# Kernel optimization log

Measured on AMD Instinct MI355X. Metric: run time of the kernel, lower is better.

## Reference

```python
"""One inference step (DEPTH layers) of a hybrid parallel-head-group decoder serving a prompt group and a sample group with the same weights.

Layer: h = RMSNorm(x); z = h @ w_in (single combined input projection whose columns are partitioned into
  [pool u | pool gate | conv GLU value | conv GLU gate | conv gate | memory query | memory gate]);
  head group A: causal multi-scale mean pooling (windows 2/4/8/16 over 4 channel groups, cumulative-sum form) minus token,
                per-group linear map, per-channel scale, times SiLU gate;
  head group B: Conformer convolution module (GLU -> causal depthwise conv width 31 -> LayerNorm over channels -> swish -> pointwise),
                times SiLU gate;
  head group C: 4-head cross-attention into 256 memory tokens, times SiLU gate;
  y = x + concat(A, B, C) @ w_out.  Final RMSNorm after the stack.

Inputs: x_prompt (BATCH, SEQ, D_MODEL), mem_prompt (BATCH, N_MEM, D_MODEL), x_sample (DEC_BATCH, DEC_SEQ, D_MODEL),
  cache_mem_k / cache_mem_v (DEPTH, DEC_BATCH, N_MEM, N_XHEADS, XHEAD_DIM),
  state_pool (DEPTH, DEC_BATCH, POOL_STATE, D_POOL)  last 15 pooling-branch input rows,
  state_conv (DEPTH, DEC_BATCH, CONV_STATE, D_CONV)  last 30 depthwise-conv input rows, then weights (leading DEPTH axis).
Output tuple:
  y_prompt (BATCH, SEQ, D_MODEL), y_sample (DEC_BATCH, DEC_SEQ, D_MODEL),
  mem_k_prompt, mem_v_prompt (DEPTH, BATCH, N_MEM, N_XHEADS, XHEAD_DIM),
  pool_state_prompt (DEPTH, BATCH, POOL_STATE, D_POOL), conv_state_prompt (DEPTH, BATCH, CONV_STATE, D_CONV),
  pool_state_sample (DEPTH, DEC_BATCH, POOL_STATE, D_POOL), conv_state_sample (DEPTH, DEC_BATCH, CONV_STATE, D_CONV).
"""
import jax, jax.numpy as jnp
from jax import lax
import numpy as np

D_MODEL = 4096
BATCH = 4
SEQ = 2048
DEPTH = 1
DEC_BATCH = 128
DEC_SEQ = 4
PAST_LEN = 16384

N_MEM = 256
D_POOL = 3 * D_MODEL // 8
D_CONV = 3 * D_MODEL // 8
D_XATTN = D_MODEL - D_POOL - D_CONV
N_XHEADS = 4
XHEAD_DIM = D_XATTN // N_XHEADS
POOL_WINDOWS = (2, 4, 8, 16)
N_POOL_GROUPS = len(POOL_WINDOWS)
POOL_GROUP = D_POOL // N_POOL_GROUPS
POOL_STATE = max(POOL_WINDOWS) - 1
CONV_WIDTH = 31
CONV_STATE = CONV_WIDTH - 1
D_IN = 2 * D_POOL + 3 * D_CONV + 2 * D_XATTN
EPS = 1e-6


def rmsnorm(x, g):
    xf = x.astype(jnp.float32)
    y = xf * lax.rsqrt(jnp.mean(xf * xf, axis=-1, keepdims=True) + EPS) * g.astype(jnp.float32)
    return y.astype(x.dtype)


def layernorm(x, g, b):
    xf = x.astype(jnp.float32)
    mu = jnp.mean(xf, axis=-1, keepdims=True)
    var = jnp.mean(jnp.square(xf - mu), axis=-1, keepdims=True)
    y = (xf - mu) * lax.rsqrt(var + EPS) * g.astype(jnp.float32) + b.astype(jnp.float32)
    return y.astype(x.dtype)


def memory_kv(mem, mem_norm_g, w_mem_k, w_mem_v):
    h = rmsnorm(mem, mem_norm_g)
    b = mem.shape[0]
    k = (h @ w_mem_k).reshape(b, N_MEM, N_XHEADS, XHEAD_DIM)
    v = (h @ w_mem_v).reshape(b, N_MEM, N_XHEADS, XHEAD_DIM)
    return k, v


def pool_mix(u, state, start_pos, w_pool, pool_scale):
    b, t, _ = u.shape
    ext = jnp.concatenate([state.astype(u.dtype), u], axis=1).astype(jnp.float32)
    cs = jnp.pad(jnp.cumsum(ext, axis=1), ((0, 0), (1, 0), (0, 0)))
    end = cs[:, POOL_STATE + 1:POOL_STATE + 1 + t]
    pos = start_pos + jnp.arange(t, dtype=jnp.int32)
    means = []
    for gi, w in enumerate(POOL_WINDOWS):
        lo_c, hi_c = gi * POOL_GROUP, (gi + 1) * POOL_GROUP
        lo = cs[:, POOL_STATE + 1 - w:POOL_STATE + 1 - w + t, lo_c:hi_c]
        cnt = jnp.minimum(w, pos + 1).astype(jnp.float32)[None, :, None]
        means.append((end[..., lo_c:hi_c] - lo) / cnt)
    pooled = jnp.concatenate(means, axis=-1) - ext[:, POOL_STATE:]
    mixed = jnp.einsum('btgc,gcd->btgd', pooled.reshape(b, t, N_POOL_GROUPS, POOL_GROUP),
                       w_pool.astype(jnp.float32)).reshape(b, t, D_POOL)
    mixed = mixed * pool_scale.astype(jnp.float32)
    return mixed.astype(u.dtype), ext[:, -POOL_STATE:].astype(u.dtype)


def conv_module(a, state, w_dw, b_dw, ln_g, ln_b, w_pw):
    ext = jnp.concatenate([state.astype(a.dtype), a], axis=1)
    y = lax.conv_general_dilated(ext, w_dw.astype(a.dtype)[:, None, :], window_strides=(1,), padding='VALID',
                                 dimension_numbers=('NWC', 'WIO', 'NWC'), feature_group_count=D_CONV)
    y = y + b_dw
    y = layernorm(y, ln_g, ln_b)
    y = jax.nn.silu(y) @ w_pw
    return y, ext[:, -CONV_STATE:]


def memory_attention(q, k, v):
    s = jnp.einsum('bthe,bmhe->bhtm', q.astype(jnp.float32), k.astype(jnp.float32)) * (XHEAD_DIM ** -0.5)
    p = jax.nn.softmax(s, axis=-1)
    o = jnp.einsum('bhtm,bmhe->bthe', p, v.astype(jnp.float32))
    b, t = q.shape[0], q.shape[1]
    return o.reshape(b, t, D_XATTN).astype(q.dtype)


def hybrid_layer(x, mem_k, mem_v, pool_state, conv_state, start_pos, norm_g, w_in, w_pool, pool_scale,
                 w_dw, b_dw, conv_ln_g, conv_ln_b, w_pw, w_out):
    b, t, _ = x.shape
    h = rmsnorm(x, norm_g)
    z = h @ w_in
    splits = np.cumsum([D_POOL, D_POOL, D_CONV, D_CONV, D_CONV, D_XATTN]).tolist()
    u_a, gate_a, glu_val, glu_gate, gate_b, q, gate_c = jnp.split(z, splits, axis=-1)
    o_a, new_pool = pool_mix(u_a, pool_state, start_pos, w_pool, pool_scale)
    o_a = o_a * jax.nn.silu(gate_a)
    a = glu_val * jax.nn.sigmoid(glu_gate)
    o_b, new_conv = conv_module(a, conv_state, w_dw, b_dw, conv_ln_g, conv_ln_b, w_pw)
    o_b = o_b * jax.nn.silu(gate_b)
    o_c = memory_attention(q.reshape(b, t, N_XHEADS, XHEAD_DIM), mem_k, mem_v) * jax.nn.silu(gate_c)
    y = x + jnp.concatenate([o_a, o_b, o_c], axis=-1) @ w_out
    return y, new_pool, new_conv


def setup_inputs(seed: int = 0) -> dict:
    key = jax.random.key(seed)
    ks = jax.random.split(key, 24)
    f32 = jnp.float32
    nrm = lambda k, shape, scale: jax.random.normal(k, shape, f32) * scale
    return {
        "x_prompt": nrm(ks[0], (BATCH, SEQ, D_MODEL), 1.0),
        "mem_prompt": nrm(ks[1], (BATCH, N_MEM, D_MODEL), 1.0),
        "x_sample": nrm(ks[2], (DEC_BATCH, DEC_SEQ, D_MODEL), 1.0),
        "cache_mem_k": nrm(ks[3], (DEPTH, DEC_BATCH, N_MEM, N_XHEADS, XHEAD_DIM), 1.0),
        "cache_mem_v": nrm(ks[4], (DEPTH, DEC_BATCH, N_MEM, N_XHEADS, XHEAD_DIM), 1.0),
        "state_pool": nrm(ks[5], (DEPTH, DEC_BATCH, POOL_STATE, D_POOL), 1.0),
        "state_conv": nrm(ks[6], (DEPTH, DEC_BATCH, CONV_STATE, D_CONV), 0.5),
        "norm_g": 1.0 + nrm(ks[7], (DEPTH, D_MODEL), 0.02),
        "mem_norm_g": 1.0 + nrm(ks[8], (DEPTH, D_MODEL), 0.02),
        "w_in": nrm(ks[9], (DEPTH, D_MODEL, D_IN), D_MODEL ** -0.5),
        "w_mem_k": nrm(ks[10], (DEPTH, D_MODEL, D_XATTN), D_MODEL ** -0.5),
        "w_mem_v": nrm(ks[11], (DEPTH, D_MODEL, D_XATTN), D_MODEL ** -0.5),
        "w_pool": nrm(ks[12], (DEPTH, N_POOL_GROUPS, POOL_GROUP, POOL_GROUP), POOL_GROUP ** -0.5),
        "pool_scale": 1.0 + nrm(ks[13], (DEPTH, D_POOL), 0.02),
        "w_dw": nrm(ks[14], (DEPTH, CONV_WIDTH, D_CONV), CONV_WIDTH ** -0.5),
        "b_dw": nrm(ks[15], (DEPTH, D_CONV), 0.01),
        "conv_ln_g": 1.0 + nrm(ks[16], (DEPTH, D_CONV), 0.02),
        "conv_ln_b": nrm(ks[17], (DEPTH, D_CONV), 0.01),
        "w_pw": nrm(ks[18], (DEPTH, D_CONV, D_CONV), D_CONV ** -0.5),
        "w_out": nrm(ks[19], (DEPTH, D_MODEL, D_MODEL), D_MODEL ** -0.5),
        "final_norm_g": 1.0 + nrm(ks[20], (D_MODEL,), 0.02),
    }


def reference(x_prompt, mem_prompt, x_sample, cache_mem_k, cache_mem_v, state_pool, state_conv,
              norm_g, mem_norm_g, w_in, w_mem_k, w_mem_v, w_pool, pool_scale, w_dw, b_dw,
              conv_ln_g, conv_ln_b, w_pw, w_out, final_norm_g):
    hp, hs = x_prompt, x_sample
    mk_p, mv_p, pool_p, conv_p, pool_s, conv_s = [], [], [], [], [], []
    for l in range(DEPTH):
        k_p, v_p = memory_kv(mem_prompt, mem_norm_g[l], w_mem_k[l], w_mem_v[l])
        zero_pool = jnp.zeros((BATCH, POOL_STATE, D_POOL), hp.dtype)
        zero_conv = jnp.zeros((BATCH, CONV_STATE, D_CONV), hp.dtype)
        hp, np_p, nc_p = hybrid_layer(hp, k_p, v_p, zero_pool, zero_conv, 0, norm_g[l], w_in[l], w_pool[l],
                                      pool_scale[l], w_dw[l], b_dw[l], conv_ln_g[l], conv_ln_b[l], w_pw[l], w_out[l])
        hs, np_s, nc_s = hybrid_layer(hs, cache_mem_k[l], cache_mem_v[l], state_pool[l], state_conv[l], PAST_LEN,
                                      norm_g[l], w_in[l], w_pool[l], pool_scale[l], w_dw[l], b_dw[l],
                                      conv_ln_g[l], conv_ln_b[l], w_pw[l], w_out[l])
        mk_p.append(k_p)
        mv_p.append(v_p)
        pool_p.append(np_p)
        conv_p.append(nc_p)
        pool_s.append(np_s)
        conv_s.append(nc_s)
    y_prompt = rmsnorm(hp, final_norm_g)
    y_sample = rmsnorm(hs, final_norm_g)
    return (y_prompt, y_sample, jnp.stack(mk_p), jnp.stack(mv_p), jnp.stack(pool_p), jnp.stack(conv_p),
            jnp.stack(pool_s), jnp.stack(conv_s))
```

## Files before the change

kernel.hip:

```cpp
#include <hip/hip_runtime.h>
#include <cstdio>
#include <cstdint>

#define LAS __attribute__((address_space(3)))
#define GAS __attribute__((address_space(1)))
typedef unsigned short bf16_t;
typedef short bf16x8 __attribute__((ext_vector_type(8)));
typedef float f32x4 __attribute__((ext_vector_type(4)));
typedef float f32x2 __attribute__((ext_vector_type(2)));
typedef unsigned u32x4 __attribute__((ext_vector_type(4)));
typedef unsigned u32x2 __attribute__((ext_vector_type(2)));
typedef GAS unsigned gu32;

constexpr int DM = 4096, NB = 4, SEQ = 2048, DB = 128, DS = 4, NMEM = 256;
constexpr int DPOOL = 1536, DCONV = 1536, DX = 1024, NH = 4, HD = 256, PGRP = 384, DIN = 9728;
constexpr int MP = NB * SEQ, MS = DB * DS, MT = MP + MS, MM = NB * NMEM;
constexpr int PSTATE = 15, CSTATE = 30, CW = 31;
constexpr float EPS = 1e-6f;

constexpr size_t O_Y = 0;
constexpr size_t O_MK = (size_t)MT * DM;
constexpr size_t O_MV = O_MK + (size_t)MM * DX;
constexpr size_t O_PSP = O_MV + (size_t)MM * DX;
constexpr size_t O_CSP = O_PSP + (size_t)NB * PSTATE * DPOOL;
constexpr size_t O_PSS = O_CSP + (size_t)NB * CSTATE * DCONV;
constexpr size_t O_CSS = O_PSS + (size_t)DB * PSTATE * DPOOL;
constexpr size_t O_END = O_CSS + (size_t)DB * CSTATE * DCONV;

constexpr size_t MiB = 1u << 20;
constexpr size_t WS_CTL = 0, CTL_BYTES = 1 * MiB;
constexpr size_t WS_WOUT = 1 * MiB;
constexpr size_t WS_WPW = WS_WOUT + 32 * MiB;
constexpr size_t WS_WPOOL = WS_WPW + 5 * MiB;
constexpr size_t WS_WPOOLF = WS_WPOOL + 2 * MiB;
constexpr size_t WS_U = WS_WPOOLF + 2 * MiB;
constexpr size_t WS_SGA = WS_U + 26 * MiB;
constexpr size_t WS_A = WS_SGA + 26 * MiB;
constexpr size_t WS_SGB = WS_A + 26 * MiB;
constexpr size_t WS_Q = WS_SGB + 26 * MiB;
constexpr size_t WS_SGC = WS_Q + 17 * MiB;
constexpr size_t WS_KP = WS_SGC + 17 * MiB;
constexpr size_t WS_VPT = WS_KP + 2 * MiB;
constexpr size_t WS_POOLED = WS_VPT + 2 * MiB;
constexpr size_t WS_CACT = WS_POOLED + 26 * MiB;
constexpr size_t WS_CAT = WS_CACT + 26 * MiB;
constexpr size_t WS_SLAB = WS_CAT + 68 * MiB;
constexpr size_t WS_ROWSS = WS_SLAB + 64 * MiB;
constexpr size_t WS_YH = WS_ROWSS + 2 * MiB;
constexpr size_t WS_HM = WS_YH + 64 * MiB;
constexpr size_t WS_H = WS_HM + 8 * MiB;
constexpr size_t WS_WKV = WS_H + 68 * MiB;
constexpr size_t WS_WIN = WS_WKV + 16 * MiB;
constexpr size_t WS_END = WS_WIN + 76 * MiB;
constexpr int CW_BAR = 4096;
constexpr int CW_QREADY = 8192;
constexpr size_t CTL_ZERO_BYTES = 40 * 1024;
static_assert((CW_QREADY + 64) * 4 <= (int)CTL_ZERO_BYTES && (CW_BAR + 3456 + 64) * 4 <= (int)CTL_ZERO_BYTES, "ctl");

constexpr int RING_BYTES = 131072;
constexpr int LDS_BYTES = 163840;
constexpr int LDSCTL_OFF = LDS_BYTES - 1024;
constexpr int NWAVES = 8, NTHR = 512;

#define RLX_AGENT __ATOMIC_RELAXED, __HIP_MEMORY_SCOPE_AGENT
#define LDS_WAIT() asm volatile("s_waitcnt lgkmcnt(0)" ::: "memory")
#define VM_WAIT() asm volatile("s_waitcnt vmcnt(0)" ::: "memory")

__device__ __forceinline__ unsigned cvt_pk_bf16(float lo, float hi) { unsigned r; asm volatile("v_cvt_pk_bf16_f32 %0, %1, %2" : "=v"(r) : "v"(lo), "v"(hi)); return r; }
__device__ __forceinline__ float bf_lo(unsigned w) { return __uint_as_float(w << 16); }
__device__ __forceinline__ float bf_hi(unsigned w) { return __uint_as_float(w & 0xffff0000u); }
__device__ __forceinline__ float fast_sigmoid(float x) { return __builtin_amdgcn_rcpf(1.0f + __builtin_amdgcn_exp2f(-1.44269504089f * x)); }
__device__ __forceinline__ float fast_silu(float x) { return x * fast_sigmoid(x); }
__device__ __forceinline__ float wave_reduce32(float (&v)[32], int lane) {
#pragma unroll
    for (int s = 0; s < 5; ++s) { const int half = 16 >> s; const bool up = (lane >> s) & 1;
#pragma unroll
        for (int i = 0; i < half; ++i) { const float keep = up ? v[i + half] : v[i], send = up ? v[i] : v[i + half]; v[i] = keep + __shfl_xor(send, 1 << s); } }
    return v[0] + __shfl_xor(v[0], 32);
}
template <class T> __device__ __forceinline__ T ldg_nt(const void* ubase, unsigned boff) { return __builtin_nontemporal_load((const GAS T*)((const char*)ubase + boff)); }
template <class T> __device__ __forceinline__ T ldg(const void* ubase, unsigned boff) { return *(const GAS T*)((const char*)ubase + boff); }
__device__ __forceinline__ float wave_sum(float v) {
#pragma unroll
    for (int o = 1; o < 64; o <<= 1) v += __shfl_xor(v, o);
    return v;
}

__device__ __forceinline__ int fresh_tid() { int t = threadIdx.x; asm volatile("" : "+v"(t)); return t; }

#define XB_TMO      128
#define XB_XCNT(j)  (256  + 64 * (j))
#define XB_XSUB(j)  (1280 + 64 * (j))
#define XB_XGEN(j)  (2304 + 64 * (j))
#define XB_TOP      3328
#define XB_TOPGEN   3392
#define XCD_BAR_WORDS 3456
#define XB_SPIN_CAP (1u << 18)
__device__ __forceinline__ unsigned xb_ld(unsigned* p)              { return __hip_atomic_load(p, __ATOMIC_RELAXED, __HIP_MEMORY_SCOPE_AGENT); }
__device__ __forceinline__ unsigned xb_add(unsigned* p, unsigned v) { return __hip_atomic_fetch_add(p, v, __ATOMIC_RELAXED, __HIP_MEMORY_SCOPE_AGENT); }
__device__ __forceinline__ unsigned xb_xcc_id() { return (unsigned)__builtin_amdgcn_s_getreg((3 << 11) | 20) & 0xFu; }
#define XB_SPIN(cond, bar) do { unsigned _sp = 0; while (cond) { __builtin_amdgcn_s_sleep(1); \
    if ((++_sp & 255u) == 0u) { if (xb_ld(&(bar)[XB_TMO])) break; if (_sp > XB_SPIN_CAP) { atomicAdd(&(bar)[XB_TMO], 1u); break; } } } } while (0)
struct XcdBarrier { unsigned* bar; unsigned x; volatile LAS unsigned* st; };
__device__ __forceinline__ XcdBarrier xcd_barrier_post(unsigned* bar, volatile LAS unsigned* st) {
    XcdBarrier b; b.bar = bar; b.x = xb_xcc_id(); b.st = st;
    if (threadIdx.x == 0) (void)xb_add(&bar[XB_XCNT(b.x)], 1u);
    return b;
}
__device__ __forceinline__ void xcd_barrier_complete(unsigned* bar, unsigned x, unsigned& nloc, unsigned& nx) {
    const unsigned G = gridDim.x * gridDim.y * gridDim.z;
    unsigned sum, cnt, mine, sp = 0u;
    for (;;) {
        sum = 0u; cnt = 0u; mine = 0u;
#pragma unroll
        for (unsigned j = 0; j < 16; ++j) { const unsigned c = xb_ld(&bar[XB_XCNT(j)]); sum += c; cnt += (c > 0u) ? 1u : 0u; mine = (j == x) ? c : mine; }
        if (sum == G) break;
        __builtin_amdgcn_s_sleep(1);
        if ((++sp & 255u) == 0u) { if (xb_ld(&bar[XB_TMO])) break; if (sp > XB_SPIN_CAP) { atomicAdd(&bar[XB_TMO], 1u); break; } }
    }
    nloc = mine > 0u ? mine : 1u; nx = cnt > 0u ? cnt : 1u;
}
__device__ __forceinline__ void xcd_barrier(const XcdBarrier& b) {
    asm volatile("s_waitcnt vmcnt(0)" ::: "memory");
    __syncthreads();
    if (threadIdx.x == 0) {
        unsigned* bar = b.bar;
        __builtin_amdgcn_s_waitcnt(0);
        unsigned nloc = b.st[0], nx = b.st[1];
        if (nloc == 0u) { xcd_barrier_complete(bar, b.x, nloc, nx); b.st[0] = nloc; b.st[1] = nx; }
        const unsigned old = xb_add(&bar[XB_XSUB(b.x)], 1u);
        const unsigned gen = old / nloc;
        if (old + 1u == (gen + 1u) * nloc) {
            __builtin_amdgcn_fence(__ATOMIC_RELEASE, "agent");
            asm volatile("s_waitcnt vmcnt(0)" ::: "memory");
            const unsigned og = xb_add(&bar[XB_TOP], 1u);
            const unsigned tg = og / nx;
            if (og + 1u == (tg + 1u) * nx) xb_add(&bar[XB_TOPGEN], 1u);
            else XB_SPIN(xb_ld(&bar[XB_TOPGEN]) == tg, bar);
            __builtin_amdgcn_fence(__ATOMIC_ACQUIRE, "agent");
            xb_add(&bar[XB_XGEN(b.x)], 1u);
            asm volatile("s_waitcnt vmcnt(0)" ::: "memory");
        } else {
            XB_SPIN(xb_ld(&bar[XB_XGEN(b.x)]) == gen, bar);
            __builtin_amdgcn_fence(__ATOMIC_ACQUIRE, "agent");
            asm volatile("s_waitcnt vmcnt(0)" ::: "memory");
        }
    }
    __syncthreads();
}

namespace pg8 {
constexpr int BM = 256, BK = 64, HALF = 128, HTB = HALF * BK * 2, STAGE_BYTES = 8 * HTB, NXCD = 8, WGM = 8;
__host__ __device__ __forceinline__ int lds_byte(int r, int c) { const int st = (r >> 4) * 2 + (c >> 5), rr = r & 15, cc = c & 31, ob = rr * 64 + cc * 2; return st * 1024 + (ob ^ (((ob >> 9) & 1) << 5)); }
__host__ __device__ __forceinline__ void stage_rc(int b, int& R, int& C) { const int st = b / 1024, sb = b % 1024, swz = sb ^ (((sb >> 9) & 1) << 5); R = (st >> 1) * 16 + swz / 64; C = (st & 1) * 32 + (swz % 64) / 2; }
__host__ __device__ __forceinline__ int perm32(int rho) { const int n = rho >> 4, i = rho & 15; return 8 * (i >> 2) + 4 * n + (i & 3); }

struct Unit { const char* A; const char* B; int pm, pn, kind, nt; };

__device__ __forceinline__ void tile_order(int L, int nM, int nN, int& pm, int& pn) {
    const int nwg = nM * nN; int wgid = L;
    { const int q = nwg / NXCD, r = nwg % NXCD, xcd = wgid % NXCD, off = wgid / NXCD; wgid = (xcd < r ? xcd * (q + 1) : r * (q + 1) + (xcd - r) * q) + off; }
    const int nig = WGM * nN, gid = wgid / nig, fm = gid * WGM, gsz = (nM - fm) < WGM ? (nM - fm) : WGM;
    pm = fm + ((wgid % nig) % gsz); pn = (wgid % nig) / gsz;
}

template <class Epi, class Sched, bool ALIGN_EPI, bool SP2>
__device__ __forceinline__ void gemm_phase(LAS unsigned char* lds, const int pitchA, const int pitchB, const Sched& S, const Epi& E) {
    const int tid = fresh_tid(), wid = __builtin_amdgcn_readfirstlane(tid >> 6), lane = tid & 63, wr = wid >> 2, wc = wid & 3, fr = lane & 15, fq = lane >> 4;
    unsigned voffA[2], voffB[2];
#pragma unroll
    for (int i = 0; i < 2; ++i) { int R, C; stage_rc(tid * 16 + i * 8192, R, C); const int Rb = (R & ~31) + perm32(R & 31);
        voffA[i] = (unsigned)(R * pitchA + C) * 2u; voffB[i] = (unsigned)(Rb * pitchB + C) * 2u; }
    const size_t kstep = (size_t)(BK * 2);
    const size_t hstepA = (size_t)HALF * pitchA * 2, hstepB = (size_t)HALF * pitchB * 2;
    const unsigned ldsw = (unsigned)wid * 1024u;
    const int aoff = lds_byte(wr * 64 + fr, fq * 8), boff = lds_byte(wc * 32 + fr, fq * 8);
#define PG8_SA(b, h) (((b) * 2 + (h)) * HTB)
#define PG8_SB(b, h) ((4 + (b) * 2 + (h)) * HTB)
#define PG8_STAGE(bufoff, gbase, voff) do { _Pragma("unroll") for (int _i = 0; _i < 2; ++_i) \
        __builtin_amdgcn_global_load_lds((const unsigned*)((const char*)(gbase) + (voff)[_i]), (LAS unsigned*)(lds + (bufoff) + ldsw + _i * 8192), 16, 0, 0); } while (0)
#define PG8_LDA(dst, b, h) do { _Pragma("unroll") for (int m = 0; m < 4; ++m) _Pragma("unroll") for (int k = 0; k < 2; ++k) dst[m][k] = *(const LAS bf16x8*)(lds + PG8_SA(b, h) + aoff + m * 2048 + k * 1024); } while (0)
#define PG8_LDB(dst, b, h) do { _Pragma("unroll") for (int n = 0; n < 2; ++n) _Pragma("unroll") for (int k = 0; k < 2; ++k) dst[n][k] = *(const LAS bf16x8*)(lds + PG8_SB(b, h) + boff + n * 2048 + k * 1024); } while (0)
#define PG8_MMA(ai, bj, At, Bt) do { __builtin_amdgcn_s_setprio(1); _Pragma("unroll") for (int m = 0; m < 4; ++m) _Pragma("unroll") for (int n = 0; n < 2; ++n) _Pragma("unroll") for (int k = 0; k < 2; ++k) \
        acc[ai][bj][m][n] = __builtin_amdgcn_mfma_f32_16x16x32_bf16(Bt[n][k], At[m][k], acc[ai][bj][m][n], 0, 0, 0); __builtin_amdgcn_s_setprio(0); } while (0)
#define PG8_WAIT_V(n) asm volatile("s_waitcnt vmcnt(" #n ")" ::: "memory")
#define PG8_WAIT_L(n) asm volatile("s_waitcnt lgkmcnt(" #n ")" ::: "memory")
#define PG8_BAR __builtin_amdgcn_s_barrier()
#define PG8_SCHED __builtin_amdgcn_sched_barrier(0)
    Unit cur, nxt; int ui = 0;
    if (!S.next(0, cur)) return;
    f32x4 acc[2][2][4][2];
#pragma unroll
    for (int a = 0; a < 2; ++a)
#pragma unroll
        for (int b = 0; b < 2; ++b)
#pragma unroll
            for (int m = 0; m < 4; ++m)
#pragma unroll
                for (int n = 0; n < 2; ++n) acc[a][b][m][n] = (f32x4){0.f, 0.f, 0.f, 0.f};
    bf16x8 At[4][2], B0[2][2], B1[2][2];
    const char* cA = cur.A; const char* cB = cur.B;
    if constexpr (SP2) {
        PG8_STAGE(PG8_SB(0, 0), cB, voffB); PG8_STAGE(PG8_SB(0, 1), cB + hstepB, voffB); PG8_STAGE(PG8_SA(0, 0), cA, voffA); PG8_STAGE(PG8_SA(0, 1), cA + hstepA, voffA);
        if (wr == 1) PG8_BAR;
        PG8_WAIT_V(2); PG8_BAR;
        PG8_STAGE(PG8_SB(1, 0), cB + kstep, voffB); PG8_STAGE(PG8_SA(1, 0), cA + kstep, voffA); PG8_STAGE(PG8_SB(1, 1), cB + hstepB + kstep, voffB);
        PG8_WAIT_V(6); PG8_BAR;
    } else {
        PG8_STAGE(PG8_SB(0, 0), cB, voffB); PG8_STAGE(PG8_SA(0, 0), cA, voffA); PG8_STAGE(PG8_SB(0, 1), cB + hstepB, voffB); PG8_STAGE(PG8_SA(0, 1), cA + hstepA, voffA);
        if (wr == 1) PG8_BAR;
        PG8_WAIT_V(4); PG8_BAR;
        PG8_STAGE(PG8_SB(1, 0), cB + kstep, voffB); PG8_STAGE(PG8_SA(1, 0), cA + kstep, voffA); PG8_STAGE(PG8_SB(1, 1), cB + hstepB + kstep, voffB);
        PG8_WAIT_V(6); PG8_BAR;
    }
    for (;;) {
        const bool has_next = S.next(ui + 1, nxt);
        const char* nA = has_next ? nxt.A : cA; const char* nB = has_next ? nxt.B : cB;
        const int nt = cur.nt;
#pragma unroll 1
        for (int t = 0; t < nt; t += 2) {
            const bool last = (t == nt - 2);
            const char* a1 = cA + (size_t)(t + 1) * kstep;
            const char* a2 = last ? nA : cA + (size_t)(t + 2) * kstep; const char* b2 = last ? nB : cB + (size_t)(t + 2) * kstep;
            const char* a3 = a2 + kstep; const char* b3 = b2 + kstep;
            if constexpr (SP2) {
            PG8_LDB(B0, 0, 0); PG8_LDB(B1, 0, 1); PG8_SCHED; PG8_LDA(At, 0, 0); PG8_STAGE(PG8_SA(1, 1), a1 + hstepA, voffA);
            PG8_WAIT_V(8); PG8_WAIT_L(0); PG8_BAR; PG8_MMA(0, 0, At, B0); PG8_MMA(0, 1, At, B1); PG8_BAR; PG8_SCHED;
            PG8_LDA(At, 0, 1); PG8_STAGE(PG8_SB(0, 0), b2, voffB); PG8_STAGE(PG8_SB(0, 1), b2 + hstepB, voffB); PG8_STAGE(PG8_SA(0, 0), a2, voffA);
            PG8_WAIT_V(8); PG8_WAIT_L(0); PG8_BAR; PG8_MMA(1, 0, At, B0); PG8_MMA(1, 1, At, B1); PG8_BAR; PG8_SCHED;
            PG8_LDB(B0, 1, 0); PG8_LDB(B1, 1, 1); PG8_SCHED; PG8_LDA(At, 1, 0); PG8_STAGE(PG8_SA(0, 1), a2 + hstepA, voffA);
            PG8_WAIT_V(8); PG8_WAIT_L(0); PG8_BAR; PG8_MMA(0, 0, At, B0); PG8_MMA(0, 1, At, B1); PG8_BAR; PG8_SCHED;
            PG8_LDA(At, 1, 1); PG8_STAGE(PG8_SB(1, 0), b3, voffB); PG8_STAGE(PG8_SB(1, 1), b3 + hstepB, voffB); PG8_STAGE(PG8_SA(1, 0), a3, voffA);
            PG8_WAIT_V(8); PG8_WAIT_L(0); PG8_BAR; PG8_MMA(1, 0, At, B0); PG8_MMA(1, 1, At, B1); PG8_BAR; PG8_SCHED;
            } else {
            PG8_LDB(B0, 0, 0); PG8_SCHED; PG8_LDA(At, 0, 0); PG8_STAGE(PG8_SA(1, 1), a1 + hstepA, voffA);
            PG8_WAIT_L(8); PG8_BAR; PG8_WAIT_L(0); PG8_MMA(0, 0, At, B0); PG8_BAR; PG8_SCHED;
            PG8_LDB(B1, 0, 1); PG8_STAGE(PG8_SB(0, 0), b2, voffB);
            PG8_BAR; PG8_WAIT_L(0); PG8_MMA(0, 1, At, B1); PG8_BAR;
            PG8_LDA(At, 0, 1); PG8_STAGE(PG8_SA(0, 0), a2, voffA);
            PG8_BAR; PG8_WAIT_L(0); PG8_MMA(1, 0, At, B0); PG8_BAR; PG8_SCHED;
            PG8_STAGE(PG8_SB(0, 1), b2 + hstepB, voffB);
            PG8_WAIT_V(6); PG8_BAR; PG8_MMA(1, 1, At, B1); PG8_BAR;
            PG8_LDB(B0, 1, 0); PG8_SCHED; PG8_LDA(At, 1, 0); PG8_STAGE(PG8_SA(0, 1), a2 + hstepA, voffA);
            PG8_WAIT_L(8); PG8_BAR; PG8_WAIT_L(0); PG8_MMA(0, 0, At, B0); PG8_BAR; PG8_SCHED;
            PG8_LDB(B1, 1, 1); PG8_STAGE(PG8_SB(1, 0), b3, voffB);
            PG8_BAR; PG8_WAIT_L(0); PG8_MMA(0, 1, At, B1); PG8_BAR;
            PG8_LDA(At, 1, 1); PG8_STAGE(PG8_SA(1, 0), a3, voffA);
            PG8_BAR; PG8_WAIT_L(0); PG8_MMA(1, 0, At, B0); PG8_BAR; PG8_SCHED;
            PG8_STAGE(PG8_SB(1, 1), b3 + hstepB, voffB);
            PG8_WAIT_V(6); PG8_BAR; PG8_MMA(1, 1, At, B1); PG8_BAR;
            }
        }
        if constexpr (ALIGN_EPI) { if (wr == 0) PG8_BAR; }
        E(acc, cur, wr, wc, fr, fq);
        if (!has_next) break;
#pragma unroll
        for (int a = 0; a < 2; ++a)
#pragma unroll
            for (int b = 0; b < 2; ++b)
#pragma unroll
                for (int m = 0; m < 4; ++m)
#pragma unroll
                    for (int n = 0; n < 2; ++n) acc[a][b][m][n] = (f32x4){0.f, 0.f, 0.f, 0.f};
        cur = nxt; cA = nA; cB = nB; ++ui;
        if constexpr (ALIGN_EPI) { if (wr == 1) PG8_BAR; }
    }
    PG8_WAIT_V(0);
    if constexpr (!ALIGN_EPI) { if (wr == 0) PG8_BAR; }
    PG8_BAR;
#undef PG8_SA
#undef PG8_SB
#undef PG8_STAGE
#undef PG8_LDA
#undef PG8_LDB
#undef PG8_MMA
#undef PG8_WAIT_V
#undef PG8_WAIT_L
#undef PG8_BAR
#undef PG8_SCHED
}
}
using pg8::Unit;

struct Args { const float* in[21]; float* out; unsigned char* ws; };
struct Frame {
    LAS unsigned char* lds;
    int tid, lane, wave, vcu, G;
    const float* in[21]; float* out; unsigned char* ws;
};
typedef const __attribute__((address_space(4))) Args KArgs;
__device__ __forceinline__ Frame make_frame(LAS unsigned char* lds) {
    Frame F; F.lds = lds;
    F.tid = fresh_tid(); F.lane = F.tid & 63; F.wave = __builtin_amdgcn_readfirstlane(F.tid >> 6);
    F.G = gridDim.x; { const int bx = blockIdx.x; F.vcu = (F.G % 8 == 0) ? (bx % 8) * (F.G / 8) + bx / 8 : bx; }
    KArgs* ka = (KArgs*)__builtin_amdgcn_kernarg_segment_ptr(); asm volatile("" : "+s"(ka));
#pragma unroll
    for (int i = 0; i < 21; ++i) F.in[i] = ka->in[i];
    F.out = ka->out; F.ws = ka->ws;
    return F;
}
#define WSP(T, off) ((T*)(F.ws + (off)))

__device__ __forceinline__ void p0_transpose_item(const float* Wsrc  , int ldw, bf16_t* dst  , int ldt, LAS float* scr, int lane) {
    const int r = lane >> 4, c4 = lane & 15;
    f32x4 v[16];
#pragma unroll
    for (int i = 0; i < 16; ++i) v[i] = __builtin_nontemporal_load((const GAS f32x4*)(Wsrc + (size_t)(4 * i + r) * ldw + 4 * c4));
#pragma unroll
    for (int i = 0; i < 16; ++i) { LAS float* s = scr + (4 * i + r) * 65 + 4 * c4; s[0] = v[i].x; s[1] = v[i].y; s[2] = v[i].z; s[3] = v[i].w; }
    LDS_WAIT(); asm volatile("" ::: "memory");
    const int c = lane & 7;
#pragma unroll
    for (int j = 0; j < 8; ++j) { const int n = (lane >> 3) + 8 * j; const LAS float* s = scr + (8 * c) * 65 + n;
        u32x4 o; o.x = cvt_pk_bf16(s[0 * 65], s[1 * 65]); o.y = cvt_pk_bf16(s[2 * 65], s[3 * 65]); o.z = cvt_pk_bf16(s[4 * 65], s[5 * 65]); o.w = cvt_pk_bf16(s[6 * 65], s[7 * 65]);
        *(GAS u32x4*)(dst + (size_t)n * ldt + 8 * c) = o; }
    LDS_WAIT(); asm volatile("" ::: "memory");
}
__device__ __forceinline__ void rms_row_to_bf16(const float* xrow, const float* g, bf16_t* orow, int lane) {
    const GAS f32x4* xr = (const GAS f32x4*)xrow + lane;
    f32x4 v[16], gv[16]; float s = 0.f;
    const GAS f32x4* gr = (const GAS f32x4*)g + lane;
#pragma unroll
    for (int j = 0; j < 16; ++j) v[j] = __builtin_nontemporal_load(xr + 64 * j);
#pragma unroll
    for (int j = 0; j < 16; ++j) gv[j] = gr[64 * j];
#pragma unroll
    for (int j = 0; j < 16; ++j) s += (v[j].x * v[j].x + v[j].y * v[j].y) + (v[j].z * v[j].z + v[j].w * v[j].w);
    const float rstd = 1.0f / sqrtf(wave_sum(s) * (1.0f / DM) + EPS);
    GAS u32x2* o8 = (GAS u32x2*)orow + lane;
#pragma unroll
    for (int j = 0; j < 16; ++j) { const f32x4 gg = gv[j]; u32x2 w; w.x = cvt_pk_bf16(v[j].x * rstd * gg.x, v[j].y * rstd * gg.y); w.y = cvt_pk_bf16(v[j].z * rstd * gg.z, v[j].w * rstd * gg.w); o8[64 * j] = w; }
}
__device__ __forceinline__ int win_src_col(int np) { const int t = np >> 8, i = np & 255; return (t >= 12 && t < 24) ? ((i < 128) ? 3072 + 128 * (t - 12) + i : 4608 + 128 * (t - 12) + (i - 128)) : np; }

constexpr int I_IN = 64 * 152, I_KV = 64 * 16, I_OUT = 64 * 64, I_PW = 24 * 24, I_PL = 6 * 6;
constexpr int NITEMS_EARLY = I_IN + 2 * I_KV, NITEMS = NITEMS_EARLY + I_OUT + I_PW + 4 * I_PL;
__device__ __forceinline__ void p0_items(Frame& F, int first, int last, int gw, int NGW) {
    LAS float* scr = (LAS float*)(F.lds + F.wave * 16640);
    bf16_t* WIN = WSP(bf16_t, WS_WIN); bf16_t* WKV = WSP(bf16_t, WS_WKV); bf16_t* WOUT = WSP(bf16_t, WS_WOUT); bf16_t* WPW = WSP(bf16_t, WS_WPW); bf16_t* WPOOL = WSP(bf16_t, WS_WPOOL);
    for (int it = first + gw; it < last; it += NGW) {
        int r = it; const float* src; bf16_t* dst; int ldw, ldt;
        if (r < I_IN) { const int kb = r / 152, nb = r % 152; src = F.in[9] + (size_t)(64 * kb) * DIN + win_src_col(64 * nb); ldw = DIN; dst = WIN + (size_t)(64 * nb) * DM + 64 * kb; ldt = DM; }
        else if ((r -= I_IN) < I_KV) { const int kb = r / 16, nb = r % 16; src = F.in[10] + (size_t)(64 * kb) * DX + 64 * nb; ldw = DX; dst = WKV + (size_t)(64 * nb) * DM + 64 * kb; ldt = DM; }
        else if ((r -= I_KV) < I_KV) { const int kb = r / 16, nb = r % 16; src = F.in[11] + (size_t)(64 * kb) * DX + 64 * nb; ldw = DX; dst = WKV + (size_t)(1024 + 64 * nb) * DM + 64 * kb; ldt = DM; }
        else if ((r -= I_KV) < I_OUT) { const int kb = r / 64, nb = r % 64; src = F.in[19] + (size_t)(64 * kb) * DM + 64 * nb; ldw = DM; dst = WOUT + (size_t)(64 * nb) * DM + 64 * kb; ldt = DM; }
        else if ((r -= I_OUT) < I_PW) { const int kb = r / 24, nb = r % 24; src = F.in[18] + (size_t)(64 * kb) * DCONV + 64 * nb; ldw = DCONV; dst = WPW + (size_t)(64 * nb) * DCONV + 64 * kb; ldt = DCONV; }
        else { r -= I_PW; const int g = r / I_PL, q = r % I_PL, kb = q / 6, nb = q % 6;
            src = F.in[12] + (size_t)g * PGRP * PGRP + (size_t)(64 * kb) * PGRP + 64 * nb; ldw = PGRP; dst = WPOOL + (size_t)g * 512 * PGRP + (size_t)(64 * nb) * PGRP + 64 * kb; ldt = PGRP; }
        p0_transpose_item(src, ldw, dst, ldt, scr, F.lane);
    }
}
__device__ __forceinline__ void p0_pool_pad(Frame& F, int gt, int NGT) {
    bf16_t* WPOOL = WSP(bf16_t, WS_WPOOL);
    for (int i = gt; i < 4 * 6144; i += NGT) { const int g = i / 6144, q = i % 6144; *(GAS u32x4*)(WPOOL + (size_t)g * 512 * PGRP + (size_t)384 * PGRP + (size_t)q * 8) = (u32x4){0u, 0u, 0u, 0u}; }
}
__device__ __forceinline__ void p0_pool_frag(Frame& F, int gt, int NGT) {
    bf16_t* WF = WSP(bf16_t, WS_WPOOLF);
    for (int i = gt; i < 4 * 24 * 12 * 64; i += NGT) { const int l = i & 63, blk = i >> 6, ks = blk % 12, nt = (blk / 12) % 24, g = blk / 288;
        const float* src = F.in[12] + (size_t)g * PGRP * PGRP + (size_t)(32 * ks + 8 * (l >> 4)) * PGRP + 16 * nt + (l & 15);
        float v[8];
#pragma unroll
        for (int e = 0; e < 8; ++e) v[e] = *(const GAS float*)(src + (size_t)e * PGRP);
        *(GAS u32x4*)(WF + (size_t)i * 8) = (u32x4){cvt_pk_bf16(v[0], v[1]), cvt_pk_bf16(v[2], v[3]), cvt_pk_bf16(v[4], v[5]), cvt_pk_bf16(v[6], v[7])}; }
}
__device__ __forceinline__ void p0_prologue(Frame& F, bool all_weights) {
    const int gw = F.vcu * NWAVES + F.wave, NGW = F.G * NWAVES;
    p0_items(F, 0, all_weights ? NITEMS : NITEMS_EARLY, gw, NGW);
    if (all_weights) { p0_pool_pad(F, F.vcu * NTHR + F.tid, F.G * NTHR); p0_pool_frag(F, F.vcu * NTHR + F.tid, F.G * NTHR); }
    bf16_t* H = WSP(bf16_t, WS_H); bf16_t* HM = WSP(bf16_t, WS_HM);
    for (int m = gw; m < MT + MM; m += NGW) {
        if (m < MP) rms_row_to_bf16(F.in[0] + (size_t)m * DM, F.in[7], H + (size_t)m * DM, F.lane);
        else if (m < MT) rms_row_to_bf16(F.in[2] + (size_t)(m - MP) * DM, F.in[7], H + (size_t)m * DM, F.lane);
        else rms_row_to_bf16(F.in[1] + (size_t)(m - MT) * DM, F.in[8], HM + (size_t)(m - MT) * DM, F.lane);
    }
}

constexpr int G1_NM = MT / 256, G1_NN = DIN / 256, G1_IN = G1_NM * G1_NN, G1_ALL = G1_IN + 48;
constexpr size_t TSTEP4K = (size_t)256 * DM * 2;
constexpr int G1_SPECIAL = 16, G1_PROMPT = (MP / 256) * G1_NN, G1_S2 = 60;
struct Sched1 {
    int G, c; const char *H, *HM, *WIN, *WKV;
    __device__ __forceinline__ bool next(int i, Unit& u) const {
        int L = i * G + c; if (L >= G1_ALL) return false;
        u.nt = DM / 64; u.kind = 0;
        if (L < G1_SPECIAL) { u.pm = MP / 256 + (L >> 3); u.pn = 30 + (L & 7); u.kind = 4; }
        else if ((L -= G1_SPECIAL) < G1_PROMPT) { int pm, pn; pg8::tile_order(L, MP / 256, G1_NN, pm, pn); u.pm = pm; u.pn = pn; }
        else if ((L -= G1_PROMPT) < G1_S2) { u.pm = MP / 256 + L / 30; u.pn = L % 30; }
        else { const int r = L - G1_S2, t = r >> 4, pm = (r >> 2) & 3, pn = r & 3; u.pm = pm; u.pn = pn; u.kind = 1 + t;
            if (t == 0) { u.A = HM + (size_t)pm * TSTEP4K; u.B = WKV + (size_t)pn * TSTEP4K; }
            else if (t == 1) { u.A = HM + (size_t)pm * TSTEP4K; u.B = WKV + (size_t)(4 + pn) * TSTEP4K; }
            else { u.A = WKV + (size_t)(4 + pm) * TSTEP4K; u.B = HM + (size_t)pn * TSTEP4K; }
            return true; }
        u.A = H + (size_t)u.pm * TSTEP4K; u.B = WIN + (size_t)u.pn * TSTEP4K;
        return true;
    }
};
struct Epi1 {
    bf16_t *U, *SGA, *A, *SGB, *Q, *SGC, *KP, *VPT; float *outK, *outV; unsigned* qready;
    __device__ __forceinline__ void operator()(const f32x4 (&acc)[2][2][4][2], const Unit& u, int wr, int wc, int fr, int fq) const {
        const int row0 = u.pm * 256 + wr * 64 + fr, cl = wc * 32 + 8 * fq;
        if (u.kind == 0 || u.kind == 4) {
            const int pn = u.pn;
            if (pn >= 12 && pn < 24) {
                bf16_t* base = A + (size_t)row0 * DCONV + (pn - 12) * 128 + cl;
#pragma unroll
                for (int ai = 0; ai < 2; ++ai)
#pragma unroll
                    for (int m = 0; m < 4; ++m) { const f32x4 v0 = acc[ai][0][m][0], v1 = acc[ai][0][m][1], g0 = acc[ai][1][m][0], g1 = acc[ai][1][m][1];
                        u32x4 w; w.x = cvt_pk_bf16(v0[0] * fast_sigmoid(g0[0]), v0[1] * fast_sigmoid(g0[1])); w.y = cvt_pk_bf16(v0[2] * fast_sigmoid(g0[2]), v0[3] * fast_sigmoid(g0[3]));
                        w.z = cvt_pk_bf16(v1[0] * fast_sigmoid(g1[0]), v1[1] * fast_sigmoid(g1[1])); w.w = cvt_pk_bf16(v1[2] * fast_sigmoid(g1[2]), v1[3] * fast_sigmoid(g1[3]));
                        *(u32x4*)(base + (size_t)(ai * 128 + m * 16) * DCONV) = w; }
            } else {
                bf16_t* dst; int ldc, colt; bool act;
                if (pn < 6) { dst = U; ldc = DPOOL; colt = pn * 256; act = false; }
                else if (pn < 12) { dst = SGA; ldc = DPOOL; colt = (pn - 6) * 256; act = true; }
                else if (pn < 30) { dst = SGB; ldc = DCONV; colt = (pn - 24) * 256; act = true; }
                else if (pn < 34) { dst = Q; ldc = DX; colt = (pn - 30) * 256; act = false; }
                else { dst = SGC; ldc = DX; colt = (pn - 34) * 256; act = true; }
                bf16_t* base = dst + (size_t)row0 * ldc + colt + cl;
#pragma unroll
                for (int ai = 0; ai < 2; ++ai)
#pragma unroll
                    for (int m = 0; m < 4; ++m)
#pragma unroll
                        for (int bj = 0; bj < 2; ++bj) { f32x4 v0 = acc[ai][bj][m][0], v1 = acc[ai][bj][m][1];
                            if (act) {
#pragma unroll
                                for (int j = 0; j < 4; ++j) { v0[j] = fast_silu(v0[j]); v1[j] = fast_silu(v1[j]); } }
                            u32x4 w; w.x = cvt_pk_bf16(v0[0], v0[1]); w.y = cvt_pk_bf16(v0[2], v0[3]); w.z = cvt_pk_bf16(v1[0], v1[1]); w.w = cvt_pk_bf16(v1[2], v1[3]);
                            *(u32x4*)(base + (size_t)(ai * 128 + m * 16) * ldc + bj * 128) = w; }
            }
        } else if (u.kind == 3) {
            bf16_t* base = VPT + (size_t)row0 * 1024 + u.pn * 256 + cl;
#pragma unroll
            for (int ai = 0; ai < 2; ++ai)
#pragma unroll
                for (int m = 0; m < 4; ++m)
#pragma unroll
                    for (int bj = 0; bj < 2; ++bj) { const f32x4 v0 = acc[ai][bj][m][0], v1 = acc[ai][bj][m][1];
                        u32x4 w; w.x = cvt_pk_bf16(v0[0], v0[1]); w.y = cvt_pk_bf16(v0[2], v0[3]); w.z = cvt_pk_bf16(v1[0], v1[1]); w.w = cvt_pk_bf16(v1[2], v1[3]);
                        *(u32x4*)(base + (size_t)(ai * 128 + m * 16) * 1024 + bj * 128) = w; }
        } else {
            float* fb = (u.kind == 1 ? outK : outV) + (size_t)row0 * 1024 + u.pn * 256 + cl;
            bf16_t* kb = KP + (size_t)row0 * 1024 + u.pn * 256 + cl;
            const bool wk = (u.kind == 1);
#pragma unroll
            for (int ai = 0; ai < 2; ++ai)
#pragma unroll
                for (int m = 0; m < 4; ++m)
#pragma unroll
                    for (int bj = 0; bj < 2; ++bj) { const f32x4 v0 = acc[ai][bj][m][0], v1 = acc[ai][bj][m][1];
                        float* p = fb + (size_t)(ai * 128 + m * 16) * 1024 + bj * 128; *(f32x4*)p = v0; *(f32x4*)(p + 4) = v1;
                        if (wk) { u32x4 w; w.x = cvt_pk_bf16(v0[0], v0[1]); w.y = cvt_pk_bf16(v0[2], v0[3]); w.z = cvt_pk_bf16(v1[0], v1[1]); w.w = cvt_pk_bf16(v1[2], v1[3]);
                            *(u32x4*)(kb + (size_t)(ai * 128 + m * 16) * 1024 + bj * 128) = w; } }
        }
        if (u.kind == 4) {
            asm volatile("s_waitcnt vmcnt(0)" ::: "memory"); __builtin_amdgcn_s_barrier(); asm volatile("" ::: "memory");
            if (threadIdx.x == 0) { __builtin_amdgcn_fence(__ATOMIC_RELEASE, "agent"); asm volatile("s_waitcnt vmcnt(0)" ::: "memory");
                __hip_atomic_fetch_add(qready, 1u, __ATOMIC_RELAXED, __HIP_MEMORY_SCOPE_AGENT); } }
    }
};

__device__ __forceinline__ f32x4 ld_bf4(const bf16_t* p) { const u32x2 w = *(const GAS u32x2*)p; return (f32x4){bf_lo(w.x), bf_hi(w.x), bf_lo(w.y), bf_hi(w.y)}; }
__device__ __forceinline__ void states_copy_rows(Frame& F, int gw, int NGW) {
    constexpr int KP_ = PSTATE - DS, KC_ = CSTATE - DS, R_P = DB * KP_, R_C = DB * KC_;
    const unsigned ln = (unsigned)F.lane;
    for (int i = gw; i < R_P + R_C; i += NGW) {
        const float* sf; float* dst;
        if (i < R_P) { const int b = i / KP_, j = i % KP_; sf = F.in[5] + (size_t)(b * PSTATE + j + DS) * DPOOL; dst = F.out + O_PSS + (size_t)(b * PSTATE + j) * DPOOL; }
        else { const int r = i - R_P, b = r / KC_, j = r % KC_; sf = F.in[6] + (size_t)(b * CSTATE + j + DS) * DCONV; dst = F.out + O_CSS + (size_t)(b * CSTATE + j) * DCONV; }
        f32x4 v[6];
#pragma unroll
        for (int k = 0; k < 6; ++k) v[k] = ldg<f32x4>(sf, (256u * k + 4u * ln) * 4u);
#pragma unroll
        for (int k = 0; k < 6; ++k) *(GAS f32x4*)((char*)dst + (256u * k + 4u * ln) * 4u) = v[k];
    }
}
__device__ __forceinline__ void p2_states(Frame& F) {
    const bf16_t* U = WSP(bf16_t, WS_U); const bf16_t* A = WSP(bf16_t, WS_A);
    constexpr int R_PSP = NB * PSTATE, R_CSP = NB * CSTATE, R_S = DB * DS;
    const unsigned ln = (unsigned)F.lane;
    for (int i = F.vcu * NWAVES + F.wave; i < R_PSP + R_CSP + 2 * R_S; i += F.G * NWAVES) {
        int r = i; const bf16_t* sb; float* dst;
        if (r < R_PSP) { const int j = r % PSTATE, b = r / PSTATE; sb = U + (size_t)(b * SEQ + SEQ - PSTATE + j) * DPOOL; dst = F.out + O_PSP + (size_t)r * DPOOL; }
        else if ((r -= R_PSP) < R_CSP) { const int j = r % CSTATE, b = r / CSTATE; sb = A + (size_t)(b * SEQ + SEQ - CSTATE + j) * DCONV; dst = F.out + O_CSP + (size_t)r * DCONV; }
        else if ((r -= R_CSP) < R_S) { const int b = r >> 2, t = r & 3; sb = U + (size_t)(MP + r) * DPOOL; dst = F.out + O_PSS + (size_t)(b * PSTATE + PSTATE - DS + t) * DPOOL; }
        else { r -= R_S; const int b = r >> 2, t = r & 3; sb = A + (size_t)(MP + r) * DCONV; dst = F.out + O_CSS + (size_t)(b * CSTATE + CSTATE - DS + t) * DCONV; }
        f32x4 v[6];
#pragma unroll
        for (int k = 0; k < 6; ++k) { const u32x2 w = ldg<u32x2>(sb, (256u * k + 4u * ln) * 2u); v[k] = (f32x4){bf_lo(w.x), bf_hi(w.x), bf_lo(w.y), bf_hi(w.y)}; }
#pragma unroll
        for (int k = 0; k < 6; ++k) *(GAS f32x4*)((char*)dst + (256u * k + 4u * ln) * 4u) = v[k];
    }
}
template <int W, bool SAMPLE> __device__ __forceinline__ void pool_task(Frame& F, int r0  , int c  , size_t src_off = WS_U, size_t dst_off = WS_POOLED) {
    const bf16_t* U = WSP(bf16_t, src_off); bf16_t* P = WSP(bf16_t, dst_off);
    constexpr bool sample = SAMPLE;
    const int pos0 = sample ? 0 : (r0 & (SEQ - 1));
    const int bs = (r0 - MP) >> 2;
    float x[W + 3][8];
#pragma unroll
    for (int i = 0; i < W + 3; ++i) {
        const int rr = i - (W - 1);
        if (rr >= 0 || (!sample && pos0 + rr >= 0)) { const u32x4 w = *(const GAS u32x4*)(U + (size_t)(r0 + rr) * DPOOL + c);
            x[i][0] = bf_lo(w.x); x[i][1] = bf_hi(w.x); x[i][2] = bf_lo(w.y); x[i][3] = bf_hi(w.y); x[i][4] = bf_lo(w.z); x[i][5] = bf_hi(w.z); x[i][6] = bf_lo(w.w); x[i][7] = bf_hi(w.w); }
        else if (sample) { const float* sp = F.in[5] + ((size_t)bs * PSTATE + (PSTATE + rr)) * DPOOL + c; const f32x4 a = *(const GAS f32x4*)sp, b = *(const GAS f32x4*)(sp + 4);
            x[i][0] = a.x; x[i][1] = a.y; x[i][2] = a.z; x[i][3] = a.w; x[i][4] = b.x; x[i][5] = b.y; x[i][6] = b.z; x[i][7] = b.w; }
        else {
#pragma unroll
            for (int e = 0; e < 8; ++e) x[i][e] = 0.f; }
    }
#pragma unroll
    for (int tk = 0; tk < 4; ++tk) {
        float s[8];
#pragma unroll
        for (int e = 0; e < 8; ++e) s[e] = 0.f;
#pragma unroll
        for (int i = 0; i < W; ++i)
#pragma unroll
            for (int e = 0; e < 8; ++e) s[e] += x[tk + i][e];
        const int pos = pos0 + tk; const float inv = sample ? (1.0f / W) : 1.0f / (float)((pos + 1 < W) ? pos + 1 : W);
        u32x4 o; o.x = cvt_pk_bf16(s[0] * inv - x[tk + W - 1][0], s[1] * inv - x[tk + W - 1][1]); o.y = cvt_pk_bf16(s[2] * inv - x[tk + W - 1][2], s[3] * inv - x[tk + W - 1][3]);
        o.z = cvt_pk_bf16(s[4] * inv - x[tk + W - 1][4], s[5] * inv - x[tk + W - 1][5]); o.w = cvt_pk_bf16(s[6] * inv - x[tk + W - 1][6], s[7] * inv - x[tk + W - 1][7]);
        *(GAS u32x4*)(P + (size_t)(r0 + tk) * DPOOL + c) = o;
    }
}
__device__ __forceinline__ void p2_pool_sample_task(Frame& F, int sidx) {
    const int R0 = (256 + sidx / 24) * 32, id = sidx % 24, g = id / 6, q = id % 6, third = q >> 1, half = q & 1;
    const int r0 = R0 + 16 * half + 4 * (F.lane >> 4), c = g * PGRP + third * 128 + (F.lane & 15) * 8;
    if (g == 0) pool_task<2, true>(F, r0, c); else if (g == 1) pool_task<4, true>(F, r0, c); else if (g == 2) pool_task<8, true>(F, r0, c); else pool_task<16, true>(F, r0, c);
}
constexpr int PL_ROWS = 32 + PSTATE, PL_STAGE = PL_ROWS * DPOOL * 2;
__device__ __forceinline__ void lds_row8(const LAS unsigned char* p, float (&x)[8]) { const u32x4 w = *(const LAS u32x4*)p;
    x[0] = bf_lo(w.x); x[1] = bf_hi(w.x); x[2] = bf_lo(w.y); x[3] = bf_hi(w.y); x[4] = bf_lo(w.z); x[5] = bf_hi(w.z); x[6] = bf_lo(w.w); x[7] = bf_hi(w.w); }
__device__ __forceinline__ void p2_pool_unit_prompt(Frame& F, int unit, int sidx = -1) {
    LAS unsigned char* S = F.lds;
    const bf16_t* U = WSP(bf16_t, WS_U); bf16_t* P = WSP(bf16_t, WS_POOLED);
    unsigned tid = (unsigned)F.tid; asm volatile("" : "+v"(tid));
    const unsigned ln = tid & 63u;
    const int R0 = unit * 32, pos_u = (unit & 63) * 32;
#pragma unroll 1
    for (int i = F.wave; i < PL_ROWS * 3; i += NWAVES) { const int row = i / 3, th = i - 3 * row, rel = row - PSTATE;
        if (pos_u + rel >= 0) __builtin_amdgcn_global_load_lds((const unsigned*)((const char*)(U + (size_t)(R0 + rel) * DPOOL) + th * 1024 + ln * 16u), (LAS unsigned*)(S + i * 1024), 16, 0, 0);
        else *(LAS u32x4*)(S + i * 1024 + ln * 16u) = (u32x4){0u, 0u, 0u, 0u}; }
    if (sidx >= 0 && sidx < 16 * 24) p2_pool_sample_task(F, sidx);
    asm volatile("s_waitcnt vmcnt(0) lgkmcnt(0)" ::: "memory"); __syncthreads();
#pragma unroll 1
    for (int k = 0; k < 3; ++k) { const unsigned id = tid + 512u * k, co = id % 192u, tg = id / 192u, g = co / 48u; const int W = 2 << g;
        const LAS unsigned char* base = S + co * 16u + (PSTATE + 4 * tg) * (DPOOL * 2);
        float s[8], x[8];
#pragma unroll
        for (int e = 0; e < 8; ++e) s[e] = 0.f;
        for (int i = 0; i < W; ++i) { lds_row8(base - i * (DPOOL * 2), x);
#pragma unroll
            for (int e = 0; e < 8; ++e) s[e] += x[e]; }
#pragma unroll
        for (int tk = 0; tk < 4; ++tk) {
            if (tk > 0) { float a[8], b[8]; lds_row8(base + tk * (DPOOL * 2), a); lds_row8(base + (tk - W) * (DPOOL * 2), b);
#pragma unroll
                for (int e = 0; e < 8; ++e) s[e] += a[e] - b[e]; }
            lds_row8(base + tk * (DPOOL * 2), x);
            const int pos = pos_u + 4 * (int)tg + tk; const float inv = 1.0f / (float)((pos + 1 < W) ? pos + 1 : W);
            u32x4 o; o.x = cvt_pk_bf16(s[0] * inv - x[0], s[1] * inv - x[1]); o.y = cvt_pk_bf16(s[2] * inv - x[2], s[3] * inv - x[3]);
            o.z = cvt_pk_bf16(s[4] * inv - x[4], s[5] * inv - x[5]); o.w = cvt_pk_bf16(s[6] * inv - x[6], s[7] * inv - x[7]);
            *(GAS u32x4*)((char*)(P + (size_t)(R0 + 4 * tg + tk) * DPOOL) + co * 16u) = o; }
    }
    LDS_WAIT(); __syncthreads();
}
constexpr int PMS_ROWS = 128 + PSTATE, PMS_PITCH = 1024;
__device__ __forceinline__ void poolmix_stage(Frame& F, int unit) {
    LAS unsigned char* S = F.lds; const bf16_t* U = WSP(bf16_t, WS_U);
    const int g = unit & 3, rb = unit >> 2, R0 = rb * 128, pos_u = (rb & 15) * 128;
    unsigned ln = (unsigned)F.lane; asm volatile("" : "+v"(ln));
#pragma unroll 1
    for (int row = F.wave; row < PMS_ROWS; row += NWAVES) { const int rel = row - PSTATE;
        if (pos_u + rel >= 0) __builtin_amdgcn_global_load_lds((const unsigned*)((const char*)(U + (size_t)(R0 + rel) * DPOOL + g * PGRP) + ln * 16u), (LAS unsigned*)(S + row * PMS_PITCH), 16, 0, 0);
        else { unsigned zz = 0u; asm volatile("" : "+v"(zz)); *(LAS u32x4*)(S + row * PMS_PITCH + ln * 16u) = (u32x4){zz, zz, zz, zz}; } }
}
constexpr int PM_ROWS = 128 + PSTATE, PM_PITCH = 1024, PM_PLP = 784;
__device__ __forceinline__ void p2_poolmix_unit(Frame& F, int unit, bool staged = false) {
    LAS unsigned char* S = F.lds;
    const bf16_t* U = WSP(bf16_t, WS_U); const bf16_t* WF = WSP(bf16_t, WS_WPOOLF); const bf16_t* SGA = WSP(bf16_t, WS_SGA); bf16_t* CAT = WSP(bf16_t, WS_CAT);
    const int g = unit & 3, rb = unit >> 2, R0 = rb * 128, pos_u = (rb & 15) * 128;
    unsigned tid = (unsigned)F.tid; asm volatile("" : "+v"(tid));
    const unsigned ln = tid & 63u, fr = ln & 15u, fq = ln >> 4;
    if (!staged) poolmix_stage(F, unit);
    const int n0 = 48 * F.wave;
    constexpr int NKS = PGRP / 32, DEPTH = 3, PM_PO = PGRP * 4 + 16;
    const bf16_t* wb = WF + (size_t)((g * 24 + 3 * F.wave) * NKS) * 512;
    const unsigned woff = ln * 16u;
    bf16x8 bq[DEPTH][3]; u32x4 gts[6]; f32x4 ps[3];
#pragma unroll
    for (int d = 0; d < DEPTH; ++d)
#pragma unroll
        for (int j = 0; j < 3; ++j) bq[d][j] = ldg<bf16x8>(wb + (size_t)(j * NKS + d) * 512, woff);
    asm volatile("s_waitcnt vmcnt(0) lgkmcnt(0)" ::: "memory"); __syncthreads();
    const int W = 2 << g;
    u32x4 pv[3][4];
#pragma unroll
    for (int k = 0; k < 3; ++k) { const unsigned id = tid + 512u * k, co = id % 48u, tg = id / 48u;
        const LAS unsigned char* base = S + co * 16u + (PSTATE + 4 * tg) * PM_PITCH;
        float s[8], x[8];
#pragma unroll
        for (int e = 0; e < 8; ++e) s[e] = 0.f;
        for (int i = 0; i < W; ++i) { lds_row8(base - i * PM_PITCH, x);
#pragma unroll
            for (int e = 0; e < 8; ++e) s[e] += x[e]; }
#pragma unroll
        for (int tk = 0; tk < 4; ++tk) {
            if (tk > 0) { float a[8], b[8]; lds_row8(base + tk * PM_PITCH, a); lds_row8(base + (tk - W) * PM_PITCH, b);
#pragma unroll
                for (int e = 0; e < 8; ++e) s[e] += a[e] - b[e]; }
            lds_row8(base + tk * PM_PITCH, x);
            const int pos = pos_u + 4 * (int)tg + tk; const float inv = 1.0f / (float)((pos + 1 < W) ? pos + 1 : W);
            u32x4 o; o.x = cvt_pk_bf16(s[0] * inv - x[0], s[1] * inv - x[1]); o.y = cvt_pk_bf16(s[2] * inv - x[2], s[3] * inv - x[3]);
            o.z = cvt_pk_bf16(s[4] * inv - x[4], s[5] * inv - x[5]); o.w = cvt_pk_bf16(s[6] * inv - x[6], s[7] * inv - x[7]);
            pv[k][tk] = o; }
    }
    LDS_WAIT(); __syncthreads();
#pragma unroll
    for (int k = 0; k < 3; ++k) { const unsigned id = tid + 512u * k, co = id % 48u, tg = id / 48u;
#pragma unroll
        for (int tk = 0; tk < 4; ++tk) *(LAS u32x4*)(S + (4 * tg + tk) * PM_PLP + co * 16u) = pv[k][tk]; }
    LDS_WAIT(); __syncthreads();
    f32x4 acc[8][3];
#pragma unroll
    for (int mi = 0; mi < 8; ++mi)
#pragma unroll
        for (int j = 0; j < 3; ++j) acc[mi][j] = (f32x4){0.f, 0.f, 0.f, 0.f};
#pragma unroll
    for (int j = 0; j < 3; ++j) ps[j] = ldg<f32x4>(F.in[13], ((unsigned)(g * PGRP + n0 + 16 * j) + 4u * fq) * 4u);
    const LAS unsigned char* ap = S + fr * PM_PLP + fq * 16u;
    bf16x8 an[4];
#pragma unroll
    for (int m = 0; m < 4; ++m) an[m] = *(const LAS bf16x8*)(ap + (16 * m) * PM_PLP);
#pragma unroll
    for (int ks = 0; ks < NKS; ++ks) {
        bf16x8 bc[3];
#pragma unroll
        for (int j = 0; j < 3; ++j) bc[j] = bq[ks % DEPTH][j];
        if (ks + DEPTH < NKS) {
#pragma unroll
            for (int j = 0; j < 3; ++j) bq[ks % DEPTH][j] = ldg<bf16x8>(wb + (size_t)(j * NKS + ks + DEPTH) * 512, woff); }
#pragma unroll
        for (int h = 0; h < 2; ++h) { bf16x8 a[4];
#pragma unroll
            for (int m = 0; m < 4; ++m) a[m] = an[m];
            const int hn = (h + 1) & 1, kn = ks + (h == 1 ? 1 : 0);
            if (kn < NKS) {
#pragma unroll
                for (int m = 0; m < 4; ++m) an[m] = *(const LAS bf16x8*)(ap + (16 * (4 * hn + m)) * PM_PLP + 64 * kn); }
#pragma unroll
            for (int m = 0; m < 4; ++m)
#pragma unroll
                for (int j = 0; j < 3; ++j) acc[4 * h + m][j] = __builtin_amdgcn_mfma_f32_16x16x32_bf16(bc[j], a[m], acc[4 * h + m][j], 0, 0, 0); }
    }
    unsigned t2 = tid; asm volatile("" : "+v"(t2));
#pragma unroll
    for (int h = 0; h < 2; ++h) {
#pragma unroll
        for (int k = 0; k < 6; ++k) { const unsigned id = t2 + 512u * k, row = id / 48u, c8 = id % 48u;
            gts[k] = ldg<u32x4>(SGA + (size_t)(R0 + 64 * h) * DPOOL + g * PGRP, (row * (unsigned)DPOOL + 8u * c8) * 2u); }
        LDS_WAIT(); __syncthreads();
#pragma unroll
        for (int m = 0; m < 4; ++m)
#pragma unroll
            for (int j = 0; j < 3; ++j) *(LAS f32x4*)(S + (16 * m + fr) * PM_PO + (n0 + 16 * j + 4 * fq) * 4) = acc[4 * h + m][j] * ps[j];
        LDS_WAIT(); __syncthreads();
#pragma unroll
        for (int k = 0; k < 6; ++k) { const unsigned id = t2 + 512u * k, row = id / 48u, c8 = id % 48u;
            const f32x4 v0 = *(const LAS f32x4*)(S + row * PM_PO + c8 * 32u), v1 = *(const LAS f32x4*)(S + row * PM_PO + c8 * 32u + 16u); const u32x4 gg = gts[k];
            u32x4 w; w.x = cvt_pk_bf16(v0[0] * bf_lo(gg.x), v0[1] * bf_hi(gg.x)); w.y = cvt_pk_bf16(v0[2] * bf_lo(gg.y), v0[3] * bf_hi(gg.y));
            w.z = cvt_pk_bf16(v1[0] * bf_lo(gg.z), v1[1] * bf_hi(gg.z)); w.w = cvt_pk_bf16(v1[2] * bf_lo(gg.w), v1[3] * bf_hi(gg.w));
            *(GAS u32x4*)((char*)(CAT + (size_t)(R0 + 64 * h + row) * DM + g * PGRP) + c8 * 16u) = w; }
    }
    LDS_WAIT(); __syncthreads();
}
template <bool SAMPLE, int NSEGS = 4> __device__ __forceinline__ void conv_block16(Frame& F, int rowA, const f32x2 (&wp)[CW], const float (&wq)[CW], f32x2 bp, float bq, LAS float* Y) {
    const bf16_t* A = WSP(bf16_t, WS_A);
    unsigned ln = (unsigned)F.lane; asm volatile("" : "+v"(ln));
    const unsigned p = 192u * (unsigned)F.wave + 2u * ln, q = 192u * (unsigned)F.wave + 128u + ln;
    constexpr int NT = SAMPLE ? 4 : 16, NSEG = SAMPLE ? NSEGS : 1, NR = NT + CW - 1, GS = 8, NG = (NR + GS - 1) / GS;
#pragma unroll
    for (int seg = 0; seg < NSEG; ++seg) {
        const int r0 = rowA + seg * NT;
        const int pos0 = SAMPLE ? 0 : (r0 & (SEQ - 1));
        const int bs = (r0 - MP) >> 2;
        f32x2 ap[NT]; float aq[NT];
#pragma unroll
        for (int t = 0; t < NT; ++t) { ap[t] = bp; aq[t] = bq; }
        f32x2 vp[3][GS]; float vq[3][GS];
#define CONV_LOAD(gi) do { _Pragma("unroll") for (int i = 0; i < GS; ++i) { const int rr = (gi) * GS + i; const int rel = rr - (CW - 1); \
            if (rr >= NR) { vp[(gi) % 3][i] = (f32x2){0.f, 0.f}; vq[(gi) % 3][i] = 0.f; } \
            else if (SAMPLE && rel < 0) { const float* sp = F.in[6] + ((size_t)bs * CSTATE + (CSTATE + rel)) * DCONV; vp[(gi) % 3][i] = ldg<f32x2>(sp, p * 4u); vq[(gi) % 3][i] = ldg<float>(sp, q * 4u); } \
            else if (SAMPLE || pos0 + rel >= 0) { const bf16_t* ar = A + (size_t)(r0 + rel) * DCONV; const unsigned w2 = ldg<unsigned>(ar, p * 2u); const unsigned w1 = ldg<unsigned short>(ar, q * 2u); \
                vp[(gi) % 3][i] = (f32x2){bf_lo(w2), bf_hi(w2)}; vq[(gi) % 3][i] = bf_lo(w1); } \
            else { vp[(gi) % 3][i] = (f32x2){0.f, 0.f}; vq[(gi) % 3][i] = 0.f; } } } while (0)
        CONV_LOAD(0); if (NG > 1) CONV_LOAD(1);
#pragma unroll
        for (int gi = 0; gi < NG; ++gi) {
            if (gi + 2 < NG) CONV_LOAD(gi + 2);
#pragma unroll
            for (int i = 0; i < GS; ++i) { const int rr = gi * GS + i;
#pragma unroll
                for (int t = 0; t < NT; ++t) { const int j = rr - t; if (rr < NR && j >= 0 && j < CW) { ap[t] += wp[j] * vp[gi % 3][i]; aq[t] += wq[j] * vq[gi % 3][i]; } } }
            __builtin_amdgcn_sched_barrier(0);
        }
#undef CONV_LOAD
#pragma unroll
        for (int t = 0; t < NT; ++t) { *(LAS f32x2*)(Y + (seg * NT + t) * DCONV + p) = ap[t]; Y[(seg * NT + t) * DCONV + q] = aq[t]; }
    }
}
__device__ __forceinline__ void conv_norm16(Frame& F, int rowA, const LAS float* Y, int ntok = 16) {
    bf16_t* CACT = WSP(bf16_t, WS_CACT);
    unsigned ln = (unsigned)F.lane; asm volatile("" : "+v"(ln));
#pragma unroll
    for (int tt = 0; tt < 2; ++tt) { const int t = 2 * F.wave + tt; if (t >= ntok) break;
        f32x4 y[6]; float s = 0.f;
#pragma unroll
        for (int k = 0; k < 6; ++k) { y[k] = *(const LAS f32x4*)(Y + t * DCONV + 256 * k + 4 * ln); s += (y[k][0] + y[k][1]) + (y[k][2] + y[k][3]); }
        const float mean = wave_sum(s) * (1.0f / DCONV); float qq = 0.f;
#pragma unroll
        for (int k = 0; k < 6; ++k) { y[k] = y[k] - mean; qq += (y[k][0] * y[k][0] + y[k][1] * y[k][1]) + (y[k][2] * y[k][2] + y[k][3] * y[k][3]); }
        const float rstd = 1.0f / sqrtf(wave_sum(qq) * (1.0f / DCONV) + EPS);
        f32x4 gk[6], bk[6];
#pragma unroll
        for (int k = 0; k < 6; ++k) { const unsigned c = 256u * k + 4u * ln; gk[k] = ldg<f32x4>(F.in[16], c * 4u); bk[k] = ldg<f32x4>(F.in[17], c * 4u); }
#pragma unroll
        for (int k = 0; k < 6; ++k) { const unsigned c = 256u * k + 4u * ln; const f32x4 g = gk[k], b = bk[k];
            const f32x4 z = y[k] * rstd * g + b;
            u32x2 o; o.x = cvt_pk_bf16(fast_silu(z[0]), fast_silu(z[1])); o.y = cvt_pk_bf16(fast_silu(z[2]), fast_silu(z[3]));
            *(GAS u32x2*)((char*)(CACT + (size_t)(rowA + t) * DCONV) + c * 2u) = o; }
    }
}
constexpr int CV_ROWS = 16 + CW - 1, CV_STAGE = CV_ROWS * DCONV * 2;
__device__ __forceinline__ void conv_stage(Frame& F, LAS unsigned char* S, int rowA, int pos0, size_t src_off = WS_A) {
    const bf16_t* A = WSP(bf16_t, src_off);
    unsigned ln = (unsigned)F.lane; asm volatile("" : "+v"(ln));
#pragma unroll 1
    for (int i = F.wave; i < CV_ROWS * 3; i += NWAVES) { const int row = i / 3, th = i - 3 * row, rel = row - (CW - 1);
        if (pos0 + rel >= 0) __builtin_amdgcn_global_load_lds((const unsigned*)((const char*)(A + (size_t)(rowA + rel) * DCONV) + th * 1024 + ln * 16u), (LAS unsigned*)(S + i * 1024), 16, 0, 0);
        else *(LAS u32x4*)(S + i * 1024 + ln * 16u) = (u32x4){0u, 0u, 0u, 0u}; }
}
constexpr int CV_TBL = 147456;
__device__ __forceinline__ void p2_conv_unit_prompt(Frame& F, int unit, int next_pm = -1, size_t src_off = WS_A, size_t dst_off = WS_CACT) {
    LAS unsigned char* S = F.lds;
    LAS float* WPT = (LAS float*)(F.lds + CV_TBL);
    LAS float* MR = WPT + 256;
    bf16_t* CACT = WSP(bf16_t, dst_off);
    unsigned ln = (unsigned)F.lane; asm volatile("" : "+v"(ln));
    const unsigned p = 192u * (unsigned)F.wave + 2u * ln, q = 192u * (unsigned)F.wave + 128u + ln;
    f32x2 wp[CW]; float wq[CW];
#pragma unroll
    for (int j = 0; j < CW; ++j) { wp[j] = ldg<f32x2>(F.in[14] + (size_t)j * DCONV, p * 4u); wq[j] = ldg<float>(F.in[14] + (size_t)j * DCONV, q * 4u); }
    const f32x2 bp = ldg<f32x2>(F.in[15], p * 4u), gp = ldg<f32x2>(F.in[16], p * 4u), hp = ldg<f32x2>(F.in[17], p * 4u);
    const float bq = ldg<float>(F.in[15], q * 4u), gq = ldg<float>(F.in[16], q * 4u), hq = ldg<float>(F.in[17], q * 4u);
    const int pos_u = (unit & 63) * 32;
    conv_stage(F, S, unit * 32, pos_u, src_off);
#pragma unroll 1
    for (int h = 0; h < 2; ++h) { const int rowA = unit * 32 + 16 * h;
        asm volatile("s_waitcnt vmcnt(0) lgkmcnt(0)" ::: "memory"); __syncthreads();
        f32x2 ap[16]; float aq[16];
#pragma unroll
        for (int t = 0; t < 16; ++t) { ap[t] = bp; aq[t] = bq; }
#pragma unroll
        for (int rg = 0; rg < CV_ROWS; rg += 8) {
            unsigned w2[8], w1[8];
#pragma unroll
            for (int i = 0; i < 8; ++i) if (rg + i < CV_ROWS) { w2[i] = *(const LAS unsigned*)(S + (rg + i) * (DCONV * 2) + p * 2u); w1[i] = *(const LAS unsigned short*)(S + (rg + i) * (DCONV * 2) + q * 2u); }
#pragma unroll
            for (int i = 0; i < 8; ++i) if (rg + i < CV_ROWS) { const int rr = rg + i; const f32x2 vp = (f32x2){bf_lo(w2[i]), bf_hi(w2[i])}; const float vq = bf_lo(w1[i]);
#pragma unroll
                for (int t = 0; t < 16; ++t) { const int j = rr - t; if (j >= 0 && j < CW) { ap[t] += wp[j] * vp; aq[t] += wq[j] * vq; } } }
            __builtin_amdgcn_sched_barrier(0); }
        LDS_WAIT(); __syncthreads();
        if (h == 0) conv_stage(F, S, rowA + 16, pos_u + 16, src_off);
        else if (next_pm >= 0) poolmix_stage(F, next_pm);
        float st[32];
#pragma unroll
        for (int t = 0; t < 16; ++t) { st[t] = (ap[t].x + ap[t].y) + aq[t]; st[16 + t] = (ap[t].x * ap[t].x + ap[t].y * ap[t].y) + aq[t] * aq[t]; }
        float tot = 0.f;
#pragma unroll
        for (int i = 0; i < 32; ++i) { const float w = wave_sum(st[i]); tot = (ln == (unsigned)i) ? w : tot; }
        if (ln < 32u) WPT[F.wave * 32 + (int)ln] = tot;
        LDS_WAIT(); __syncthreads();
        if (F.tid < 16) { float s1 = 0.f, s2 = 0.f;
#pragma unroll
            for (int w = 0; w < 8; ++w) { s1 += WPT[w * 32 + F.tid]; s2 += WPT[w * 32 + 16 + F.tid]; }
            const float mean = s1 * (1.0f / DCONV), var = fmaxf(s2 * (1.0f / DCONV) - mean * mean, 0.f);
            MR[2 * F.tid] = mean; MR[2 * F.tid + 1] = 1.0f / sqrtf(var + EPS); }
        LDS_WAIT(); __syncthreads();
#pragma unroll
        for (int t = 0; t < 16; ++t) { const f32x2 mr = *(const LAS f32x2*)(MR + 2 * t);
            const float z0 = (ap[t].x - mr.x) * mr.y * gp.x + hp.x, z1 = (ap[t].y - mr.x) * mr.y * gp.y + hp.y, z2 = (aq[t] - mr.x) * mr.y * gq + hq;
            char* orow = (char*)(CACT + (size_t)(rowA + t) * DCONV);
            *(GAS unsigned*)(orow + p * 2u) = cvt_pk_bf16(fast_silu(z0), fast_silu(z1));
            *(GAS unsigned short*)(orow + q * 2u) = (unsigned short)(cvt_pk_bf16(fast_silu(z2), 0.f) & 0xffffu); }
    }
    LDS_WAIT(); __syncthreads();
}
__device__ __forceinline__ void p2_conv_unit_sample(Frame& F, int bs) {
    LAS float* Y = (LAS float*)F.lds;
    unsigned p = 192u * (unsigned)F.wave + 2u * (unsigned)F.lane, q = 192u * (unsigned)F.wave + 128u + (unsigned)F.lane;
    asm volatile("" : "+v"(p), "+v"(q));
    f32x2 wp[CW]; float wq[CW];
#pragma unroll
    for (int j = 0; j < CW; ++j) { wp[j] = ldg<f32x2>(F.in[14] + (size_t)j * DCONV, p * 4u); wq[j] = ldg<float>(F.in[14] + (size_t)j * DCONV, q * 4u); }
    const f32x2 bp = ldg<f32x2>(F.in[15], p * 4u); const float bq = ldg<float>(F.in[15], q * 4u);
    const int rowA = MP + bs * DS;
    conv_block16<true, 1>(F, rowA, wp, wq, bp, bq, Y);
    LDS_WAIT(); __syncthreads();
    conv_norm16(F, rowA, Y, DS);
    LDS_WAIT(); __syncthreads();
}
__device__ __forceinline__ void stage_tile256(LAS unsigned char* T, const bf16_t* g, int pitch, int tid_) {
    unsigned tid = (unsigned)tid_; asm volatile("" : "+v"(tid));
    const unsigned r5 = tid >> 5, ch = tid & 31u, voff = r5 * (unsigned)pitch * 2u + ch * 16u, loff = r5 * 512u + ((ch ^ (r5 & 15u)) << 4);
    u32x4 v[16];
#pragma unroll
    for (int i = 0; i < 16; ++i) v[i] = ldg<u32x4>(g + (size_t)(16 * i) * pitch, voff);
#pragma unroll
    for (int i = 0; i < 16; ++i) *(LAS u32x4*)(T + loff + i * 8192) = v[i];
}
__device__ __forceinline__ void p2_attn_prompt_unit(Frame& F, int unit) {
    const int qb = unit & 15, h = (unit >> 4) & 3, b = unit >> 6;
    int ln_ = F.lane; asm volatile("" : "+v"(ln_));
    const int fr = ln_ & 15, g = ln_ >> 4;
    const int row = b * SEQ + qb * 128 + F.wave * 16 + fr;
    const bf16_t* Q = WSP(bf16_t, WS_Q); const bf16_t* KP = WSP(bf16_t, WS_KP); const bf16_t* VPT = WSP(bf16_t, WS_VPT); const bf16_t* SGC = WSP(bf16_t, WS_SGC); bf16_t* CAT = WSP(bf16_t, WS_CAT);
    LAS unsigned char* T = F.lds;
    stage_tile256(T, KP + (size_t)(b * NMEM) * DX + h * HD, DX, F.tid);
    bf16x8 qf[8];
#pragma unroll
    for (int ks = 0; ks < 8; ++ks) qf[ks] = *(const GAS bf16x8*)(Q + (size_t)row * DX + h * HD + 32 * ks + 8 * g);
    LDS_WAIT(); __syncthreads();
    f32x4 s[16];
    const int xt = g ^ fr;
#pragma unroll
    for (int nb = 0; nb < 16; ++nb) { s[nb] = (f32x4){0.f, 0.f, 0.f, 0.f}; bf16x8 kf[8];
#pragma unroll
        for (int ks = 0; ks < 8; ++ks) kf[ks] = *(const LAS bf16x8*)(T + (16 * nb + fr) * 512 + (((4 * ks) ^ xt) << 4));
#pragma unroll
        for (int ks = 0; ks < 8; ++ks) s[nb] = __builtin_amdgcn_mfma_f32_16x16x32_bf16(kf[ks], qf[ks], s[nb], 0, 0, 0); }
    float mx = -3.0e38f;
#pragma unroll
    for (int nb = 0; nb < 16; ++nb) mx = fmaxf(fmaxf(fmaxf(s[nb][0], s[nb][1]), fmaxf(s[nb][2], s[nb][3])), mx);
    mx = fmaxf(mx, __shfl_xor(mx, 16)); mx = fmaxf(mx, __shfl_xor(mx, 32));
    const float sc = 0.0625f * 1.44269504089f; float sum = 0.f;
#pragma unroll
    for (int nb = 0; nb < 16; ++nb)
#pragma unroll
        for (int r = 0; r < 4; ++r) { const float p = __builtin_amdgcn_exp2f((s[nb][r] - mx) * sc); s[nb][r] = p; sum += p; }
    sum += __shfl_xor(sum, 16); sum += __shfl_xor(sum, 32);
    const float inv = 1.0f / sum;
    bf16x8 pf[8];
#pragma unroll
    for (int i = 0; i < 8; ++i) { u32x4 w; w.x = cvt_pk_bf16(s[2 * i][0], s[2 * i][1]); w.y = cvt_pk_bf16(s[2 * i][2], s[2 * i][3]); w.z = cvt_pk_bf16(s[2 * i + 1][0], s[2 * i + 1][1]); w.w = cvt_pk_bf16(s[2 * i + 1][2], s[2 * i + 1][3]);
        pf[i] = __builtin_bit_cast(bf16x8, w); }
    u32x2 gts[16];
#pragma unroll
    for (int eb = 0; eb < 16; ++eb) gts[eb] = *(const GAS u32x2*)(SGC + (size_t)row * DX + h * HD + 16 * eb + 4 * g);
    __syncthreads();
    stage_tile256(T, VPT + (size_t)(h * HD) * DX + b * NMEM, DX, F.tid);
    LDS_WAIT(); __syncthreads();
#pragma unroll
    for (int eb = 0; eb < 16; ++eb) { f32x4 o = (f32x4){0.f, 0.f, 0.f, 0.f};
        u32x2 lo[8], hi[8];
#pragma unroll
        for (int i = 0; i < 8; ++i) { const int e = 16 * eb + fr;
            const LAS unsigned char* rp = T + e * 512 + 8 * (g & 1);
            lo[i] = *(const LAS u32x2*)(rp + (((4 * i + (g >> 1)) ^ fr) << 4)); hi[i] = *(const LAS u32x2*)(rp + (((4 * i + 2 + (g >> 1)) ^ fr) << 4)); }
#pragma unroll
        for (int i = 0; i < 8; ++i) { const u32x4 w = (u32x4){lo[i].x, lo[i].y, hi[i].x, hi[i].y};
            o = __builtin_amdgcn_mfma_f32_16x16x32_bf16(__builtin_bit_cast(bf16x8, w), pf[i], o, 0, 0, 0); }
        const u32x2 gt = gts[eb];
        u32x2 w; w.x = cvt_pk_bf16(o[0] * inv * bf_lo(gt.x), o[1] * inv * bf_hi(gt.x)); w.y = cvt_pk_bf16(o[2] * inv * bf_lo(gt.y), o[3] * inv * bf_hi(gt.y));
        *(GAS u32x2*)(CAT + (size_t)row * DM + 3072 + h * HD + 16 * eb + 4 * g) = w; }
    LDS_WAIT(); __syncthreads();
}
__device__ __forceinline__ void attn_sample_head_unit(Frame& F, int unit) {
    const int b = unit >> 2, head = unit & 3;
    unsigned ln = (unsigned)F.lane; asm volatile("" : "+v"(ln));
    const unsigned hk = ln >> 5, e0 = (ln & 31u) * 8u;
    const bf16_t* Q = WSP(bf16_t, WS_Q); const bf16_t* SGC = WSP(bf16_t, WS_SGC); bf16_t* CAT = WSP(bf16_t, WS_CAT);
    LAS float* SL = (LAS float*)F.lds;
    LAS float* OL = (LAS float*)(F.lds + 4096);
    float q[4][8];
#pragma unroll
    for (int t = 0; t < 4; ++t) { const u32x4 w = ldg<u32x4>(Q + (size_t)(MP + b * DS + t) * DX + head * HD, e0 * 2u);
        q[t][0] = bf_lo(w.x); q[t][1] = bf_hi(w.x); q[t][2] = bf_lo(w.y); q[t][3] = bf_hi(w.y); q[t][4] = bf_lo(w.z); q[t][5] = bf_hi(w.z); q[t][6] = bf_lo(w.w); q[t][7] = bf_hi(w.w); }
    const float* Kc = F.in[3] + (size_t)b * NMEM * DX + head * HD + (size_t)(32 * F.wave) * DX;
    const float* Vc = F.in[4] + (size_t)b * NMEM * DX + head * HD + (size_t)(32 * F.wave) * DX;
    const unsigned koff = hk * (DX * 4u) + e0 * 4u;
#pragma unroll 1
    for (int kb = 0; kb < 2; ++kb) {
        f32x4 ka[8], kc[8];
#pragma unroll
        for (int j = 0; j < 8; ++j) { const float* pp = Kc + (size_t)(16 * kb + 2 * j) * DX; ka[j] = ldg_nt<f32x4>(pp, koff); kc[j] = ldg_nt<f32x4>(pp, koff + 16u); }
#pragma unroll
        for (int j = 0; j < 8; ++j) { float d[4];
#pragma unroll
            for (int t = 0; t < 4; ++t) d[t] = (ka[j].x * q[t][0] + ka[j].y * q[t][1]) + (ka[j].z * q[t][2] + ka[j].w * q[t][3]) + (kc[j].x * q[t][4] + kc[j].y * q[t][5]) + (kc[j].z * q[t][6] + kc[j].w * q[t][7]);
#pragma unroll
            for (int t = 0; t < 4; ++t) {
#pragma unroll
                for (int o = 1; o < 32; o <<= 1) d[t] += __shfl_xor(d[t], o); }
            if ((ln & 31u) == 0u) *(LAS f32x4*)(SL + (32 * F.wave + 16 * kb + 2 * j + (int)hk) * 4) = (f32x4){d[0], d[1], d[2], d[3]}; } }
    LDS_WAIT(); __syncthreads();
    if (F.wave < 4) { const int st = F.wave; float v[4]; float mx = -3.0e38f;
#pragma unroll
        for (int i = 0; i < 4; ++i) { v[i] = SL[(ln + 64u * i) * 4 + st]; mx = fmaxf(mx, v[i]); }
#pragma unroll
        for (int o = 1; o < 64; o <<= 1) mx = fmaxf(mx, __shfl_xor(mx, o));
        float sum = 0.f;
#pragma unroll
        for (int i = 0; i < 4; ++i) { v[i] = __builtin_amdgcn_exp2f((v[i] - mx) * (0.0625f * 1.44269504089f)); sum += v[i]; }
        sum = wave_sum(sum); const float inv = 1.0f / sum;
#pragma unroll
        for (int i = 0; i < 4; ++i) SL[(ln + 64u * i) * 4 + st] = v[i] * inv; }
    LDS_WAIT(); __syncthreads();
    float o[4][8];
#pragma unroll
    for (int t = 0; t < 4; ++t)
#pragma unroll
        for (int e = 0; e < 8; ++e) o[t][e] = 0.f;
#pragma unroll 1
    for (int kb = 0; kb < 2; ++kb) {
        f32x4 va[8], vc[8];
#pragma unroll
        for (int j = 0; j < 8; ++j) { const float* pp = Vc + (size_t)(16 * kb + 2 * j) * DX; va[j] = ldg_nt<f32x4>(pp, koff); vc[j] = ldg_nt<f32x4>(pp, koff + 16u); }
#pragma unroll
        for (int j = 0; j < 8; ++j) { const f32x4 pr = *(const LAS f32x4*)(SL + (32 * F.wave + 16 * kb + 2 * j + (int)hk) * 4);
#pragma unroll
            for (int t = 0; t < 4; ++t) { o[t][0] += pr[t] * va[j].x; o[t][1] += pr[t] * va[j].y; o[t][2] += pr[t] * va[j].z; o[t][3] += pr[t] * va[j].w; o[t][4] += pr[t] * vc[j].x; o[t][5] += pr[t] * vc[j].y; o[t][6] += pr[t] * vc[j].z; o[t][7] += pr[t] * vc[j].w; } } }
#pragma unroll
    for (int t = 0; t < 4; ++t)
#pragma unroll
        for (int e = 0; e < 8; ++e) o[t][e] += __shfl_xor(o[t][e], 32);
    if (hk == 0u) {
#pragma unroll
        for (int t = 0; t < 4; ++t) { LAS float* pp = OL + (F.wave * 4 + t) * 256 + e0; *(LAS f32x4*)pp = (f32x4){o[t][0], o[t][1], o[t][2], o[t][3]}; *(LAS f32x4*)(pp + 4) = (f32x4){o[t][4], o[t][5], o[t][6], o[t][7]}; } }
    LDS_WAIT(); __syncthreads();
    if (F.tid < 256) { const int t = F.tid >> 6, e = (F.tid & 63) * 4;
        f32x4 a = (f32x4){0.f, 0.f, 0.f, 0.f};
#pragma unroll
        for (int w = 0; w < 8; ++w) a += *(const LAS f32x4*)(OL + (w * 4 + t) * 256 + e);
        const size_t row = (size_t)(MP + b * DS + t); const int col = head * HD + e;
        const u32x2 gt = *(const GAS u32x2*)(SGC + row * DX + col);
        u32x2 w; w.x = cvt_pk_bf16(a[0] * bf_lo(gt.x), a[1] * bf_hi(gt.x)); w.y = cvt_pk_bf16(a[2] * bf_lo(gt.y), a[3] * bf_hi(gt.y));
        *(GAS u32x2*)(CAT + row * DM + 3072 + col) = w; }
    LDS_WAIT(); __syncthreads();
}

constexpr int NAS_UNITS = DB * NH, NAS_FREE_FROM = G1_ALL - 5 * 256;
constexpr int P2_NAS = 256, P2_NAP = 256, P2_NCV = 256 + MS / 16, P2_NPL = MT / 32;
__device__ __forceinline__ void p2_mixers(LAS unsigned char* lds) {
    if ((int)gridDim.x != 256) { Frame F = make_frame(lds); for (int u = F.vcu; u < NAS_UNITS; u += F.G) attn_sample_head_unit(F, u); }
    { Frame F = make_frame(lds); for (int u = F.vcu; u < P2_NAP; u += F.G) p2_attn_prompt_unit(F, u); }
    { Frame F = make_frame(lds); for (int bs = (F.vcu + F.G - 64) % F.G; bs < DB; bs += F.G) p2_conv_unit_sample(F, bs); }
    { Frame F = make_frame(lds); const bool one = (int)gridDim.x == 256;
      for (int u = F.vcu; u < 256; u += F.G) p2_conv_unit_prompt(F, u, one ? u : -1); }
    { Frame F = make_frame(lds); const bool fused = (int)gridDim.x == 256;
      for (int u = F.vcu; u < 256; u += F.G) p2_poolmix_unit(F, u, fused); }
    { Frame F = make_frame(lds);
      for (int sidx = ((F.vcu + F.G - 192) % F.G) * NWAVES + F.wave; sidx < 16 * 24; sidx += F.G * NWAVES) p2_pool_sample_task(F, sidx); }
    { Frame F = make_frame(lds); p2_states(F); if ((int)gridDim.x != 256) states_copy_rows(F, F.vcu * NWAVES + F.wave, F.G * NWAVES); }
}

struct Sched3pw { int G, c; const char *CACT, *WPW;
    __device__ __forceinline__ bool next(int i, Unit& u) const { const int L = i * G + c; if (L >= G1_NM * 6) return false;
        int pm, pn; pg8::tile_order(L, G1_NM, 6, pm, pn); u.pm = pm; u.pn = pn; u.kind = 0; u.nt = DCONV / 64; u.A = CACT + (size_t)pm * 256 * DCONV * 2; u.B = WPW + (size_t)pn * 256 * DCONV * 2; return true; } };
struct Sched3pl { int G, c; const char *POOLED, *WPOOL;
    __device__ __forceinline__ bool next(int i, Unit& u) const { const int L = i * G + c; if (L >= 2 * 8) return false;
        const int pm = MP / 256 + (L >> 3), pn = L & 7; u.pm = pm; u.pn = pn; u.kind = 1; u.nt = PGRP / 64; const int g = pn >> 1;
        u.A = POOLED + (size_t)pm * 256 * DPOOL * 2 + (size_t)g * PGRP * 2; u.B = WPOOL + (size_t)pn * 256 * PGRP * 2; return true; } };
template <int KIND> struct Epi3 {
    const bf16_t *SGA, *SGB; const float* pscale; bf16_t* CAT;
    __device__ __forceinline__ void operator()(const f32x4 (&acc)[2][2][4][2], const Unit& u, int wr, int wc, int fr, int fq) const {
        const int row0 = u.pm * 256 + wr * 64 + fr, cl = wc * 32 + 8 * fq;
        if constexpr (KIND == 0) {
            const int col0 = u.pn * 256 + cl;
            u32x4 gts[2][4][2];
#pragma unroll
            for (int ai = 0; ai < 2; ++ai)
#pragma unroll
                for (int m = 0; m < 4; ++m)
#pragma unroll
                    for (int bj = 0; bj < 2; ++bj) gts[ai][m][bj] = *(const u32x4*)(SGB + (size_t)(row0 + ai * 128 + m * 16) * DCONV + col0 + bj * 128);
#pragma unroll
            for (int ai = 0; ai < 2; ++ai)
#pragma unroll
                for (int m = 0; m < 4; ++m)
#pragma unroll
                    for (int bj = 0; bj < 2; ++bj) { const size_t r = (size_t)(row0 + ai * 128 + m * 16); const int c = col0 + bj * 128;
                        const u32x4 gt = gts[ai][m][bj]; const f32x4 v0 = acc[ai][bj][m][0], v1 = acc[ai][bj][m][1];
                        u32x4 w; w.x = cvt_pk_bf16(v0[0] * bf_lo(gt.x), v0[1] * bf_hi(gt.x)); w.y = cvt_pk_bf16(v0[2] * bf_lo(gt.y), v0[3] * bf_hi(gt.y));
                        w.z = cvt_pk_bf16(v1[0] * bf_lo(gt.z), v1[1] * bf_hi(gt.z)); w.w = cvt_pk_bf16(v1[2] * bf_lo(gt.w), v1[3] * bf_hi(gt.w));
                        *(u32x4*)(CAT + r * DM + DPOOL + c) = w; }
        } else {
            const int g = u.pn >> 1, half = u.pn & 1;
#pragma unroll
            for (int bj = 0; bj < 2; ++bj) { const int cg = half * 256 + bj * 128 + cl;
                if (!(half == 1 && bj == 1)) { const int c = g * PGRP + cg;
                    const f32x4 s0 = *(const f32x4*)(pscale + c), s1 = *(const f32x4*)(pscale + c + 4);
                    u32x4 gts[2][4];
#pragma unroll
                    for (int ai = 0; ai < 2; ++ai)
#pragma unroll
                        for (int m = 0; m < 4; ++m) gts[ai][m] = *(const u32x4*)(SGA + (size_t)(row0 + ai * 128 + m * 16) * DPOOL + c);
#pragma unroll
                    for (int ai = 0; ai < 2; ++ai)
#pragma unroll
                        for (int m = 0; m < 4; ++m) { const size_t r = (size_t)(row0 + ai * 128 + m * 16);
                            const u32x4 gt = gts[ai][m]; const f32x4 v0 = acc[ai][bj][m][0] * s0, v1 = acc[ai][bj][m][1] * s1;
                            u32x4 w; w.x = cvt_pk_bf16(v0[0] * bf_lo(gt.x), v0[1] * bf_hi(gt.x)); w.y = cvt_pk_bf16(v0[2] * bf_lo(gt.y), v0[3] * bf_hi(gt.y));
                            w.z = cvt_pk_bf16(v1[0] * bf_lo(gt.z), v1[1] * bf_hi(gt.z)); w.w = cvt_pk_bf16(v1[2] * bf_lo(gt.w), v1[3] * bf_hi(gt.w));
                            *(u32x4*)(CAT + r * DM + c) = w; } } }
        }
    }
};

struct Sched4 { int G, c; const char *CAT, *WOUT;
    __device__ __forceinline__ bool next(int i, Unit& u) const {
        constexpr int NPT = (MP / 256) * 16;
        const int L = i * G + c;
        if (L < NPT) { int pm, pn; pg8::tile_order(L, MP / 256, 16, pm, pn); u.pm = pm; u.pn = pn; u.kind = 0; u.nt = DM / 64; u.A = CAT + (size_t)pm * TSTEP4K; u.B = WOUT + (size_t)pn * TSTEP4K; return true; }
        const int q = L - NPT; if (q >= 256) return false;
        const int r = q >> 3, p = q & 7, pm = MP / 256 + (r >> 4), pn = r & 15;
        u.pm = pm; u.pn = pn; u.kind = 1 + p; u.nt = 8; u.A = CAT + (size_t)pm * TSTEP4K + (size_t)p * 1024; u.B = WOUT + (size_t)pn * TSTEP4K + (size_t)p * 1024; return true;
    }
};
__device__ __forceinline__ unsigned pk_f16(float a, float b) { return (unsigned)__builtin_bit_cast(unsigned short, (_Float16)a) | ((unsigned)__builtin_bit_cast(unsigned short, (_Float16)b) << 16); }
__device__ __forceinline__ float h_lo(unsigned w) { return (float)__builtin_bit_cast(_Float16, (unsigned short)(w & 0xffffu)); }
__device__ __forceinline__ float h_hi(unsigned w) { return (float)__builtin_bit_cast(_Float16, (unsigned short)(w >> 16)); }
struct Epi4 {
    unsigned short* y; unsigned short* part;
    __device__ __forceinline__ void operator()(const f32x4 (&acc)[2][2][4][2], const Unit& u, int wr, int wc, int fr, int fq) const {
        const int row0 = u.pm * 256 + wr * 64 + fr, col0 = u.pn * 256 + wc * 32 + 8 * fq;
        if (u.kind == 0) {
            unsigned short* yb = y + (size_t)row0 * DM + col0;
#pragma unroll
            for (int ai = 0; ai < 2; ++ai)
#pragma unroll
                for (int m = 0; m < 4; ++m) { unsigned short* yp = yb + (size_t)(ai * 128 + m * 16) * DM;
                    const f32x4 y0 = acc[ai][0][m][0], y1 = acc[ai][0][m][1], y2 = acc[ai][1][m][0], y3 = acc[ai][1][m][1];
                    *(u32x4*)yp = (u32x4){pk_f16(y0[0], y0[1]), pk_f16(y0[2], y0[3]), pk_f16(y1[0], y1[1]), pk_f16(y1[2], y1[3])}; *(u32x4*)(yp + 128) = (u32x4){pk_f16(y2[0], y2[1]), pk_f16(y2[2], y2[3]), pk_f16(y3[0], y3[1]), pk_f16(y3[2], y3[3])}; }
        } else {
            unsigned short* pb = part + ((size_t)(u.kind - 1) * MS + (size_t)(row0 - MP)) * DM + col0;
#pragma unroll
            for (int ai = 0; ai < 2; ++ai)
#pragma unroll
                for (int m = 0; m < 4; ++m) { unsigned short* pp = pb + (size_t)(ai * 128 + m * 16) * DM;
                    const f32x4 y0 = acc[ai][0][m][0], y1 = acc[ai][0][m][1], y2 = acc[ai][1][m][0], y3 = acc[ai][1][m][1];
                    *(u32x4*)pp = (u32x4){pk_f16(y0[0], y0[1]), pk_f16(y0[2], y0[3]), pk_f16(y1[0], y1[1]), pk_f16(y1[2], y1[3])}; *(u32x4*)(pp + 128) = (u32x4){pk_f16(y2[0], y2[1]), pk_f16(y2[2], y2[3]), pk_f16(y3[0], y3[1]), pk_f16(y3[2], y3[3])}; }
        }
    }
};

template <bool SAMPLE> __device__ __forceinline__ void p5_row(Frame& F, int m, float* dst) {
    f32x4 v[16];
    const GAS f32x4* x8 = (const GAS f32x4*)((SAMPLE ? F.in[2] + (size_t)(m - MP) * DM : F.in[0] + (size_t)m * DM)) + 2 * F.lane;
    if (!SAMPLE) {
        const GAS u32x4* yr = (const GAS u32x4*)(F.ws + WS_YH + (size_t)m * DM * 2) + F.lane;
        u32x4 w[8];
#pragma unroll
        for (int j = 0; j < 8; ++j) { w[j] = yr[64 * j]; v[2 * j] = x8[128 * j]; v[2 * j + 1] = x8[128 * j + 1]; }
#pragma unroll
        for (int j = 0; j < 8; ++j) { v[2 * j] += (f32x4){h_lo(w[j].x), h_hi(w[j].x), h_lo(w[j].y), h_hi(w[j].y)}; v[2 * j + 1] += (f32x4){h_lo(w[j].z), h_hi(w[j].z), h_lo(w[j].w), h_hi(w[j].w)}; }
    } else {
#pragma unroll
        for (int j = 0; j < 8; ++j) { v[2 * j] = x8[128 * j]; v[2 * j + 1] = x8[128 * j + 1]; }
#pragma unroll 2
        for (int p = 0; p < 8; ++p) { const GAS u32x4* pr = (const GAS u32x4*)(F.ws + WS_SLAB + ((size_t)p * MS + (m - MP)) * DM * 2) + F.lane;
            u32x4 w[8];
#pragma unroll
            for (int j = 0; j < 8; ++j) w[j] = pr[64 * j];
#pragma unroll
            for (int j = 0; j < 8; ++j) { v[2 * j] += (f32x4){h_lo(w[j].x), h_hi(w[j].x), h_lo(w[j].y), h_hi(w[j].y)}; v[2 * j + 1] += (f32x4){h_lo(w[j].z), h_hi(w[j].z), h_lo(w[j].w), h_hi(w[j].w)}; } }
    }
    float s = 0.f;
#pragma unroll
    for (int j = 0; j < 16; ++j) s += (v[j].x * v[j].x + v[j].y * v[j].y) + (v[j].z * v[j].z + v[j].w * v[j].w);
    const float rstd = 1.0f / sqrtf(wave_sum(s) * (1.0f / DM) + EPS);
    const GAS f32x4* g8 = (const GAS f32x4*)F.in[20] + 2 * F.lane; GAS f32x4* y8 = (GAS f32x4*)(dst + (size_t)m * DM) + 2 * F.lane;
    f32x4 gv[16];
#pragma unroll
    for (int j = 0; j < 8; ++j) { gv[2 * j] = g8[128 * j]; gv[2 * j + 1] = g8[128 * j + 1]; }
#pragma unroll
    for (int j = 0; j < 8; ++j) { y8[128 * j] = v[2 * j] * rstd * gv[2 * j]; y8[128 * j + 1] = v[2 * j + 1] * rstd * gv[2 * j + 1]; }
}
__device__ __forceinline__ void p5_final_norm(Frame& F, float* dst) {
    const int gw = F.vcu * NWAVES + F.wave, NGW = F.G * NWAVES;
    for (int r = F.wave * F.G + F.vcu; r < MS; r += NGW) p5_row<true>(F, MP + r, dst);
    for (int m = gw; m < MP; m += NGW) p5_row<false>(F, m, dst);
}

__global__ void __launch_bounds__(NTHR, 2) hybrid_fwd(Args args) {
    extern __shared__ __attribute__((aligned(16))) unsigned char lds_raw[];
    LAS unsigned char* lds = (LAS unsigned char*)lds_raw;
    volatile LAS unsigned* MISC = (volatile LAS unsigned*)(lds + LDSCTL_OFF);
    if (threadIdx.x < 64) MISC[threadIdx.x] = 0u;
    __syncthreads();
    XcdBarrier bar = xcd_barrier_post((unsigned*)(args.ws + WS_CTL) + CW_BAR, MISC + 8);

    { Frame F = make_frame(lds); p0_prologue(F, (int)gridDim.x != 256); }
    xcd_barrier(bar);
    { Frame F = make_frame(lds);
      Sched1 S{F.G, (int)blockIdx.x, (const char*)(F.ws + WS_H), (const char*)(F.ws + WS_HM), (const char*)(F.ws + WS_WIN), (const char*)(F.ws + WS_WKV)};
      Epi1 E{WSP(bf16_t, WS_U), WSP(bf16_t, WS_SGA), WSP(bf16_t, WS_A), WSP(bf16_t, WS_SGB), WSP(bf16_t, WS_Q), WSP(bf16_t, WS_SGC), WSP(bf16_t, WS_KP), WSP(bf16_t, WS_VPT), F.out + O_MK, F.out + O_MV, (unsigned*)(F.ws + WS_CTL) + CW_QREADY};
      pg8::gemm_phase<Epi1, Sched1, true, true>(F.lds, DM, DM, S, E); }
    if ((int)blockIdx.x >= NAS_FREE_FROM && (int)gridDim.x == 256) {
        Frame F = make_frame(lds);
        if (F.tid < 64) { unsigned* fl = (unsigned*)(F.ws + WS_CTL) + CW_QREADY; unsigned sp = 0;
            while (__hip_atomic_load(fl, __ATOMIC_RELAXED, __HIP_MEMORY_SCOPE_AGENT) < (unsigned)G1_SPECIAL) { __builtin_amdgcn_s_sleep(4); if (++sp > (1u << 22)) break; }
            __builtin_amdgcn_fence(__ATOMIC_ACQUIRE, "agent"); }
        asm volatile("s_waitcnt vmcnt(0)" ::: "memory"); __syncthreads();
        for (int u = (int)blockIdx.x - NAS_FREE_FROM; u < NAS_UNITS; u += 256 - NAS_FREE_FROM) attn_sample_head_unit(F, u);
    }
    {
        constexpr int NFREE = 256 - NAS_FREE_FROM, N3 = NAS_UNITS - 2 * NFREE, NLATE = NFREE - N3;
        const int idx = (int)blockIdx.x - NAS_FREE_FROM - N3;
        if (idx >= 0 && (int)gridDim.x == 256) { Frame F = make_frame(lds);
            p0_items(F, NITEMS_EARLY, NITEMS, idx * NWAVES + F.wave, NLATE * NWAVES);
            p0_pool_pad(F, idx * NTHR + F.tid, NLATE * NTHR); p0_pool_frag(F, idx * NTHR + F.tid, NLATE * NTHR); }
    }
    if ((int)blockIdx.x >= NAS_FREE_FROM && (int)gridDim.x == 256) {
        Frame F = make_frame(lds); states_copy_rows(F, ((int)blockIdx.x - NAS_FREE_FROM) * NWAVES + F.wave, (256 - NAS_FREE_FROM) * NWAVES); }
    xcd_barrier(bar);
    p2_mixers(lds);
    xcd_barrier(bar);
    { Frame F = make_frame(lds);
      Epi3<0> E{WSP(bf16_t, WS_SGA), WSP(bf16_t, WS_SGB), F.in[13], WSP(bf16_t, WS_CAT)};
      Sched3pw Sw{F.G, (int)blockIdx.x, (const char*)(F.ws + WS_CACT), (const char*)(F.ws + WS_WPW)};
      pg8::gemm_phase<Epi3<0>, Sched3pw, true, true>(F.lds, DCONV, DCONV, Sw, E); }
    { Frame F = make_frame(lds);
      Epi3<1> E{WSP(bf16_t, WS_SGA), WSP(bf16_t, WS_SGB), F.in[13], WSP(bf16_t, WS_CAT)};
      Sched3pl Sp{F.G, (int)((blockIdx.x + 52) % F.G), (const char*)(F.ws + WS_POOLED), (const char*)(F.ws + WS_WPOOL)};
      pg8::gemm_phase<Epi3<1>, Sched3pl, true, true>(F.lds, DPOOL, PGRP, Sp, E); }
    xcd_barrier(bar);
    { Frame F = make_frame(lds);
      Sched4 S{F.G, (int)blockIdx.x, (const char*)(F.ws + WS_CAT), (const char*)(F.ws + WS_WOUT)};
      Epi4 E{(unsigned short*)(F.ws + WS_YH), (unsigned short*)(F.ws + WS_SLAB)};
      pg8::gemm_phase<Epi4, Sched4, true, true>(F.lds, DM, DM, S, E); }
    xcd_barrier(bar);
    { Frame F = make_frame(lds); p5_final_norm(F, F.out + O_Y); }
}

extern "C" void kernel_launch(void* const* d_in, const int* in_sizes, int n_in, void* d_out, int out_size, void* d_ws, size_t ws_size, hipStream_t stream) {
    static int grid = 0;
    if (grid == 0) {
        if (n_in != 21 || (size_t)out_size != O_END || ws_size < WS_END) { fprintf(stderr, "kernel_launch: unexpected shapes: n_in %d out %d ws %zu (need %zu)\n", n_in, out_size, ws_size, (size_t)WS_END); grid = -1; return; }
        int dev = 0, cus = 0, per_cu = 0;
        if (hipGetDevice(&dev) != hipSuccess || hipDeviceGetAttribute(&cus, hipDeviceAttributeMultiprocessorCount, dev) != hipSuccess) { grid = -1; return; }
        if (hipFuncSetAttribute((const void*)hybrid_fwd, hipFuncAttributeMaxDynamicSharedMemorySize, LDS_BYTES) != hipSuccess) { fprintf(stderr, "kernel_launch: hipFuncSetAttribute failed\n"); grid = -1; return; }
        if (hipOccupancyMaxActiveBlocksPerMultiprocessor(&per_cu, (const void*)hybrid_fwd, NTHR, LDS_BYTES) != hipSuccess || per_cu < 1) { fprintf(stderr, "kernel_launch: occupancy query reports %d blocks per CU\n", per_cu); }
        (void)hipGetLastError();
        grid = cus;
    }
    if (grid < 0) return;
    unsigned char* wsb = (unsigned char*)d_ws + ((ws_size - WS_END) & ~(size_t)(2 * MiB - 1));
    if (hipMemsetAsync((char*)wsb + WS_CTL, 0, CTL_ZERO_BYTES, stream) != hipSuccess) { fprintf(stderr, "kernel_launch: memset failed\n"); return; }
    Args a{};
    for (int i = 0; i < 21; ++i) a.in[i] = (const float*)d_in[i];
    a.out = (float*)d_out; a.ws = wsb;
    hipLaunchKernelGGL(hybrid_fwd, dim3(grid), dim3(NTHR), LDS_BYTES, stream, a);
}
```

Baseline: 1.093 ms.

## Split grid barriers into arrive/wait and prefetch operands across barriers

Grid-wide barriers become separate arrive and wait steps. Independent loads are issued between them: depthwise conv weights, the first B tile of the following GEMMs, and the residual input rows for the final norm. The barrier also drops the per-XCD generation counter and waits directly on the top-level generation. Other changes ride along: DPP-based wave reductions in place of shuffle trees, hoisted gate loads in pool-mix, V-tile prefetch in sample attention, a ring-indexed conv tail stage, and reordering of the mixer work items. Together these aim to hide global-load latency and barrier stalls, at the cost of more register pressure and a changed barrier generation protocol that could be subtly wrong.

```diff
diff --git a/kernel.hip b/kernel.hip
--- a/kernel.hip
+++ b/kernel.hip
@@ -80,11 +80,14 @@
 }
 template <class T> __device__ __forceinline__ T ldg_nt(const void* ubase, unsigned boff) { return __builtin_nontemporal_load((const GAS T*)((const char*)ubase + boff)); }
 template <class T> __device__ __forceinline__ T ldg(const void* ubase, unsigned boff) { return *(const GAS T*)((const char*)ubase + boff); }
+template <int CTRL, int RM> __device__ __forceinline__ float dppf(float v) { return __builtin_bit_cast(float, __builtin_amdgcn_update_dpp(0, __builtin_bit_cast(int, v), CTRL, RM, 0xF, false)); }
+__device__ __forceinline__ float row_sum_dpp(float v) {
+    v += dppf<0xB1, 0xF>(v); v += dppf<0x4E, 0xF>(v); v += dppf<0x141, 0xF>(v); v += dppf<0x140, 0xF>(v); return v; }
+__device__ __forceinline__ float half_sum_dpp(float v) {
+    v = row_sum_dpp(v); v += dppf<0x142, 0xA>(v); return v; }
 __device__ __forceinline__ float wave_sum(float v) {
-#pragma unroll
-    for (int o = 1; o < 64; o <<= 1) v += __shfl_xor(v, o);
-    return v;
-}
+    v = half_sum_dpp(v); v += dppf<0x143, 0xC>(v);
+    return __builtin_bit_cast(float, __builtin_amdgcn_readlane(__builtin_bit_cast(int, v), 63)); }
 
 __device__ __forceinline__ int fresh_tid() { int t = threadIdx.x; asm volatile("" : "+v"(t)); return t; }
 
@@ -138,10 +141,47 @@
             if (og + 1u == (tg + 1u) * nx) xb_add(&bar[XB_TOPGEN], 1u);
             else XB_SPIN(xb_ld(&bar[XB_TOPGEN]) == tg, bar);
             __builtin_amdgcn_fence(__ATOMIC_ACQUIRE, "agent");
-            xb_add(&bar[XB_XGEN(b.x)], 1u);
             asm volatile("s_waitcnt vmcnt(0)" ::: "memory");
         } else {
-            XB_SPIN(xb_ld(&bar[XB_XGEN(b.x)]) == gen, bar);
+            XB_SPIN(xb_ld(&bar[XB_TOPGEN]) == gen, bar);
+            __builtin_amdgcn_fence(__ATOMIC_ACQUIRE, "agent");
+            asm volatile("s_waitcnt vmcnt(0)" ::: "memory");
+        }
+    }
+    __syncthreads();
+}
+
+struct XbState { unsigned gen, tg; bool lastx, lastt; };
+__device__ __forceinline__ XbState xcd_barrier_arrive(const XcdBarrier& b) {
+    asm volatile("s_waitcnt vmcnt(0)" ::: "memory");
+    __syncthreads();
+    unsigned* bar = b.bar;
+    XbState st; st.gen = 0u; st.tg = 0u; st.lastx = false; st.lastt = false;
+    if (threadIdx.x == 0) {
+        __builtin_amdgcn_s_waitcnt(0);
+        unsigned nloc = b.st[0], nx = b.st[1];
+        if (nloc == 0u) { xcd_barrier_complete(bar, b.x, nloc, nx); b.st[0] = nloc; b.st[1] = nx; }
+        const unsigned old = xb_add(&bar[XB_XSUB(b.x)], 1u);
+        st.gen = old / nloc; st.lastx = (old + 1u == (st.gen + 1u) * nloc);
+        if (st.lastx) {
+            __builtin_amdgcn_fence(__ATOMIC_RELEASE, "agent");
+            asm volatile("s_waitcnt vmcnt(0)" ::: "memory");
+            const unsigned og = xb_add(&bar[XB_TOP], 1u);
+            st.tg = og / nx; st.lastt = (og + 1u == (st.tg + 1u) * nx);
+            if (st.lastt) xb_add(&bar[XB_TOPGEN], 1u);
+        }
+    }
+    return st;
+}
+__device__ __forceinline__ void xcd_barrier_wait(const XcdBarrier& b, const XbState& st) {
+    unsigned* bar = b.bar;
+    if (threadIdx.x == 0) {
+        if (st.lastx) {
+            if (!st.lastt) XB_SPIN(xb_ld(&bar[XB_TOPGEN]) == st.tg, bar);
+            __builtin_amdgcn_fence(__ATOMIC_ACQUIRE, "agent");
+            asm volatile("s_waitcnt vmcnt(0)" ::: "memory");
+        } else {
+            XB_SPIN(xb_ld(&bar[XB_TOPGEN]) == st.gen, bar);
             __builtin_amdgcn_fence(__ATOMIC_ACQUIRE, "agent");
             asm volatile("s_waitcnt vmcnt(0)" ::: "memory");
         }
@@ -164,7 +204,20 @@
     pm = fm + ((wgid % nig) % gsz); pn = (wgid % nig) / gsz;
 }
 
-template <class Epi, class Sched, bool ALIGN_EPI, bool SP2>
+template <class Sched> __device__ __forceinline__ void prestage_B(LAS unsigned char* lds, const int pitchB, const Sched& S) {
+    Unit u; if (!S.next(0, u)) return;
+    const int tid = fresh_tid(), wid = __builtin_amdgcn_readfirstlane(tid >> 6);
+    unsigned voffB[2];
+#pragma unroll
+    for (int i = 0; i < 2; ++i) { int R, C; stage_rc(tid * 16 + i * 8192, R, C); const int Rb = (R & ~31) + perm32(R & 31); voffB[i] = (unsigned)(Rb * pitchB + C) * 2u; }
+    const size_t hstepB = (size_t)HALF * pitchB * 2; const unsigned ldsw = (unsigned)wid * 1024u;
+#pragma unroll
+    for (int h = 0; h < 2; ++h)
+#pragma unroll
+        for (int i = 0; i < 2; ++i)
+            __builtin_amdgcn_global_load_lds((const unsigned*)(u.B + h * hstepB + voffB[i]), (LAS unsigned*)(lds + (4 + h) * HTB + ldsw + i * 8192), 16, 0, 0);
+}
+template <class Epi, class Sched, bool ALIGN_EPI, bool SP2, bool BPRE = false>
 __device__ __forceinline__ void gemm_phase(LAS unsigned char* lds, const int pitchA, const int pitchB, const Sched& S, const Epi& E) {
     const int tid = fresh_tid(), wid = __builtin_amdgcn_readfirstlane(tid >> 6), lane = tid & 63, wr = wid >> 2, wc = wid & 3, fr = lane & 15, fq = lane >> 4;
     unsigned voffA[2], voffB[2];
@@ -201,7 +254,8 @@
     bf16x8 At[4][2], B0[2][2], B1[2][2];
     const char* cA = cur.A; const char* cB = cur.B;
     if constexpr (SP2) {
-        PG8_STAGE(PG8_SB(0, 0), cB, voffB); PG8_STAGE(PG8_SB(0, 1), cB + hstepB, voffB); PG8_STAGE(PG8_SA(0, 0), cA, voffA); PG8_STAGE(PG8_SA(0, 1), cA + hstepA, voffA);
+        if constexpr (!BPRE) { PG8_STAGE(PG8_SB(0, 0), cB, voffB); PG8_STAGE(PG8_SB(0, 1), cB + hstepB, voffB); }
+        PG8_STAGE(PG8_SA(0, 0), cA, voffA); PG8_STAGE(PG8_SA(0, 1), cA + hstepA, voffA);
         if (wr == 1) PG8_BAR;
         PG8_WAIT_V(2); PG8_BAR;
         PG8_STAGE(PG8_SB(1, 0), cB + kstep, voffB); PG8_STAGE(PG8_SA(1, 0), cA + kstep, voffA); PG8_STAGE(PG8_SB(1, 1), cB + hstepB + kstep, voffB);
@@ -589,7 +643,7 @@
     constexpr int NKS = PGRP / 32, DEPTH = 3, PM_PO = PGRP * 4 + 16;
     const bf16_t* wb = WF + (size_t)((g * 24 + 3 * F.wave) * NKS) * 512;
     const unsigned woff = ln * 16u;
-    bf16x8 bq[DEPTH][3]; u32x4 gts[6]; f32x4 ps[3];
+    bf16x8 bq[DEPTH][3]; u32x4 gA[6], gB[6]; f32x4 ps[3];
 #pragma unroll
     for (int d = 0; d < DEPTH; ++d)
 #pragma unroll
@@ -657,10 +711,11 @@
     }
     unsigned t2 = tid; asm volatile("" : "+v"(t2));
 #pragma unroll
+    for (int k = 0; k < 6; ++k) { const unsigned id = t2 + 512u * k, row = id / 48u, c8 = id % 48u;
+        gA[k] = ldg<u32x4>(SGA + (size_t)R0 * DPOOL + g * PGRP, (row * (unsigned)DPOOL + 8u * c8) * 2u);
+        gB[k] = ldg<u32x4>(SGA + (size_t)(R0 + 64) * DPOOL + g * PGRP, (row * (unsigned)DPOOL + 8u * c8) * 2u); }
+#pragma unroll
     for (int h = 0; h < 2; ++h) {
-#pragma unroll
-        for (int k = 0; k < 6; ++k) { const unsigned id = t2 + 512u * k, row = id / 48u, c8 = id % 48u;
-            gts[k] = ldg<u32x4>(SGA + (size_t)(R0 + 64 * h) * DPOOL + g * PGRP, (row * (unsigned)DPOOL + 8u * c8) * 2u); }
         LDS_WAIT(); __syncthreads();
 #pragma unroll
         for (int m = 0; m < 4; ++m)
@@ -669,13 +724,14 @@
         LDS_WAIT(); __syncthreads();
 #pragma unroll
         for (int k = 0; k < 6; ++k) { const unsigned id = t2 + 512u * k, row = id / 48u, c8 = id % 48u;
-            const f32x4 v0 = *(const LAS f32x4*)(S + row * PM_PO + c8 * 32u), v1 = *(const LAS f32x4*)(S + row * PM_PO + c8 * 32u + 16u); const u32x4 gg = gts[k];
+            const f32x4 v0 = *(const LAS f32x4*)(S + row * PM_PO + c8 * 32u), v1 = *(const LAS f32x4*)(S + row * PM_PO + c8 * 32u + 16u); const u32x4 gg = h ? gB[k] : gA[k];
             u32x4 w; w.x = cvt_pk_bf16(v0[0] * bf_lo(gg.x), v0[1] * bf_hi(gg.x)); w.y = cvt_pk_bf16(v0[2] * bf_lo(gg.y), v0[3] * bf_hi(gg.y));
             w.z = cvt_pk_bf16(v1[0] * bf_lo(gg.z), v1[1] * bf_hi(gg.z)); w.w = cvt_pk_bf16(v1[2] * bf_lo(gg.w), v1[3] * bf_hi(gg.w));
             *(GAS u32x4*)((char*)(CAT + (size_t)(R0 + 64 * h + row) * DM + g * PGRP) + c8 * 16u) = w; }
     }
     LDS_WAIT(); __syncthreads();
 }
+struct ConvW { f32x2 wp[CW]; float wq[CW]; f32x2 bp; float bq; };
 template <bool SAMPLE, int NSEGS = 4> __device__ __forceinline__ void conv_block16(Frame& F, int rowA, const f32x2 (&wp)[CW], const float (&wq)[CW], f32x2 bp, float bq, LAS float* Y) {
     const bf16_t* A = WSP(bf16_t, WS_A);
     unsigned ln = (unsigned)F.lane; asm volatile("" : "+v"(ln));
@@ -742,8 +798,15 @@
         if (pos0 + rel >= 0) __builtin_amdgcn_global_load_lds((const unsigned*)((const char*)(A + (size_t)(rowA + rel) * DCONV) + th * 1024 + ln * 16u), (LAS unsigned*)(S + i * 1024), 16, 0, 0);
         else *(LAS u32x4*)(S + i * 1024 + ln * 16u) = (u32x4){0u, 0u, 0u, 0u}; }
 }
+__device__ __forceinline__ void conv_stage_tail(Frame& F, LAS unsigned char* S, int rowA, size_t src_off = WS_A) {
+    const bf16_t* A = WSP(bf16_t, src_off);
+    unsigned ln = (unsigned)F.lane; asm volatile("" : "+v"(ln));
+#pragma unroll 1
+    for (int i = F.wave; i < 16 * 3; i += NWAVES) { const int row = i / 3, th = i - 3 * row;
+        __builtin_amdgcn_global_load_lds((const unsigned*)((const char*)(A + (size_t)(rowA + row) * DCONV) + th * 1024 + ln * 16u), (LAS unsigned*)(S + i * 1024), 16, 0, 0); }
+}
 constexpr int CV_TBL = 147456;
-__device__ __forceinline__ void p2_conv_unit_prompt(Frame& F, int unit, int next_pm = -1, size_t src_off = WS_A, size_t dst_off = WS_CACT) {
+__device__ __forceinline__ void p2_conv_unit_prompt(Frame& F, int unit, int next_pm, const ConvW& cw, size_t src_off = WS_A, size_t dst_off = WS_CACT) {
     LAS unsigned char* S = F.lds;
     LAS float* WPT = (LAS float*)(F.lds + CV_TBL);
     LAS float* MR = WPT + 256;
@@ -752,13 +815,14 @@
     const unsigned p = 192u * (unsigned)F.wave + 2u * ln, q = 192u * (unsigned)F.wave + 128u + ln;
     f32x2 wp[CW]; float wq[CW];
 #pragma unroll
-    for (int j = 0; j < CW; ++j) { wp[j] = ldg<f32x2>(F.in[14] + (size_t)j * DCONV, p * 4u); wq[j] = ldg<float>(F.in[14] + (size_t)j * DCONV, q * 4u); }
-    const f32x2 bp = ldg<f32x2>(F.in[15], p * 4u), gp = ldg<f32x2>(F.in[16], p * 4u), hp = ldg<f32x2>(F.in[17], p * 4u);
-    const float bq = ldg<float>(F.in[15], q * 4u), gq = ldg<float>(F.in[16], q * 4u), hq = ldg<float>(F.in[17], q * 4u);
+    for (int j = 0; j < CW; ++j) { wp[j] = cw.wp[j]; wq[j] = cw.wq[j]; }
+    const f32x2 bp = cw.bp, gp = ldg<f32x2>(F.in[16], p * 4u), hp = ldg<f32x2>(F.in[17], p * 4u);
+    const float bq = cw.bq, gq = ldg<float>(F.in[16], q * 4u), hq = ldg<float>(F.in[17], q * 4u);
     const int pos_u = (unit & 63) * 32;
     conv_stage(F, S, unit * 32, pos_u, src_off);
 #pragma unroll 1
     for (int h = 0; h < 2; ++h) { const int rowA = unit * 32 + 16 * h;
+        const int ringLo = h * 16 * (DCONV * 2), ringHi = -h * (CW - 1) * (DCONV * 2);
         asm volatile("s_waitcnt vmcnt(0) lgkmcnt(0)" ::: "memory"); __syncthreads();
         f32x2 ap[16]; float aq[16];
 #pragma unroll
@@ -767,21 +831,22 @@
         for (int rg = 0; rg < CV_ROWS; rg += 8) {
             unsigned w2[8], w1[8];
 #pragma unroll
-            for (int i = 0; i < 8; ++i) if (rg + i < CV_ROWS) { w2[i] = *(const LAS unsigned*)(S + (rg + i) * (DCONV * 2) + p * 2u); w1[i] = *(const LAS unsigned short*)(S + (rg + i) * (DCONV * 2) + q * 2u); }
+            for (int i = 0; i < 8; ++i) if (rg + i < CV_ROWS) { const LAS unsigned char* rp = S + (rg + i) * (DCONV * 2) + ((rg + i) < CW - 1 ? ringLo : ringHi);
+                w2[i] = *(const LAS unsigned*)(rp + p * 2u); w1[i] = *(const LAS unsigned short*)(rp + q * 2u); }
 #pragma unroll
             for (int i = 0; i < 8; ++i) if (rg + i < CV_ROWS) { const int rr = rg + i; const f32x2 vp = (f32x2){bf_lo(w2[i]), bf_hi(w2[i])}; const float vq = bf_lo(w1[i]);
 #pragma unroll
                 for (int t = 0; t < 16; ++t) { const int j = rr - t; if (j >= 0 && j < CW) { ap[t] += wp[j] * vp; aq[t] += wq[j] * vq; } } }
             __builtin_amdgcn_sched_barrier(0); }
         LDS_WAIT(); __syncthreads();
-        if (h == 0) conv_stage(F, S, rowA + 16, pos_u + 16, src_off);
+        if (h == 0) conv_stage_tail(F, S, rowA + 16, src_off);
         else if (next_pm >= 0) poolmix_stage(F, next_pm);
         float st[32];
 #pragma unroll
         for (int t = 0; t < 16; ++t) { st[t] = (ap[t].x + ap[t].y) + aq[t]; st[16 + t] = (ap[t].x * ap[t].x + ap[t].y * ap[t].y) + aq[t] * aq[t]; }
         float tot = 0.f;
 #pragma unroll
-        for (int i = 0; i < 32; ++i) { const float w = wave_sum(st[i]); tot = (ln == (unsigned)i) ? w : tot; }
+        for (int i = 0; i < 32; ++i) { const float w = wave_sum(st[i]); asm volatile("v_writelane_b32 %0, %1, %2" : "+v"(tot) : "s"(w), "n"(i)); }
         if (ln < 32u) WPT[F.wave * 32 + (int)ln] = tot;
         LDS_WAIT(); __syncthreads();
         if (F.tid < 16) { float s1 = 0.f, s2 = 0.f;
@@ -799,14 +864,14 @@
     }
     LDS_WAIT(); __syncthreads();
 }
-__device__ __forceinline__ void p2_conv_unit_sample(Frame& F, int bs) {
+__device__ __forceinline__ void p2_conv_unit_sample(Frame& F, int bs, const ConvW& cw) {
     LAS float* Y = (LAS float*)F.lds;
     unsigned p = 192u * (unsigned)F.wave + 2u * (unsigned)F.lane, q = 192u * (unsigned)F.wave + 128u + (unsigned)F.lane;
     asm volatile("" : "+v"(p), "+v"(q));
     f32x2 wp[CW]; float wq[CW];
 #pragma unroll
-    for (int j = 0; j < CW; ++j) { wp[j] = ldg<f32x2>(F.in[14] + (size_t)j * DCONV, p * 4u); wq[j] = ldg<float>(F.in[14] + (size_t)j * DCONV, q * 4u); }
-    const f32x2 bp = ldg<f32x2>(F.in[15], p * 4u); const float bq = ldg<float>(F.in[15], q * 4u);
+    for (int j = 0; j < CW; ++j) { wp[j] = cw.wp[j]; wq[j] = cw.wq[j]; }
+    const f32x2 bp = cw.bp; const float bq = cw.bq;
     const int rowA = MP + bs * DS;
     conv_block16<true, 1>(F, rowA, wp, wq, bp, bq, Y);
     LDS_WAIT(); __syncthreads();
@@ -819,6 +884,18 @@
     u32x4 v[16];
 #pragma unroll
     for (int i = 0; i < 16; ++i) v[i] = ldg<u32x4>(g + (size_t)(16 * i) * pitch, voff);
+#pragma unroll
+    for (int i = 0; i < 16; ++i) *(LAS u32x4*)(T + loff + i * 8192) = v[i];
+}
+__device__ __forceinline__ void stage_tile256_load(u32x4 (&v)[16], const bf16_t* g, int pitch, int tid_) {
+    unsigned tid = (unsigned)tid_; asm volatile("" : "+v"(tid));
+    const unsigned r5 = tid >> 5, ch = tid & 31u, voff = r5 * (unsigned)pitch * 2u + ch * 16u;
+#pragma unroll
+    for (int i = 0; i < 16; ++i) v[i] = ldg<u32x4>(g + (size_t)(16 * i) * pitch, voff);
+}
+__device__ __forceinline__ void stage_tile256_store(LAS unsigned char* T, const u32x4 (&v)[16], int tid_) {
+    unsigned tid = (unsigned)tid_; asm volatile("" : "+v"(tid));
+    const unsigned r5 = tid >> 5, ch = tid & 31u, loff = r5 * 512u + ((ch ^ (r5 & 15u)) << 4);
 #pragma unroll
     for (int i = 0; i < 16; ++i) *(LAS u32x4*)(T + loff + i * 8192) = v[i];
 }
@@ -833,6 +910,8 @@
     bf16x8 qf[8];
 #pragma unroll
     for (int ks = 0; ks < 8; ++ks) qf[ks] = *(const GAS bf16x8*)(Q + (size_t)row * DX + h * HD + 32 * ks + 8 * g);
+    u32x4 vv[16];
+    stage_tile256_load(vv, VPT + (size_t)(h * HD) * DX + b * NMEM, DX, F.tid);
     LDS_WAIT(); __syncthreads();
     f32x4 s[16];
     const int xt = g ^ fr;
@@ -857,38 +936,46 @@
 #pragma unroll
     for (int i = 0; i < 8; ++i) { u32x4 w; w.x = cvt_pk_bf16(s[2 * i][0], s[2 * i][1]); w.y = cvt_pk_bf16(s[2 * i][2], s[2 * i][3]); w.z = cvt_pk_bf16(s[2 * i + 1][0], s[2 * i + 1][1]); w.w = cvt_pk_bf16(s[2 * i + 1][2], s[2 * i + 1][3]);
         pf[i] = __builtin_bit_cast(bf16x8, w); }
-    u32x2 gts[16];
-#pragma unroll
-    for (int eb = 0; eb < 16; ++eb) gts[eb] = *(const GAS u32x2*)(SGC + (size_t)row * DX + h * HD + 16 * eb + 4 * g);
+    const int gcol = (g & 1) ? 16 + 4 * (g - 1) : 4 * g;
+    u32x4 gq[8];
+#pragma unroll
+    for (int k = 0; k < 8; ++k) gq[k] = *(const GAS u32x4*)(SGC + (size_t)row * DX + h * HD + 32 * k + gcol);
     __syncthreads();
-    stage_tile256(T, VPT + (size_t)(h * HD) * DX + b * NMEM, DX, F.tid);
-    LDS_WAIT(); __syncthreads();
-#pragma unroll
-    for (int eb = 0; eb < 16; ++eb) { f32x4 o = (f32x4){0.f, 0.f, 0.f, 0.f};
-        u32x2 lo[8], hi[8];
-#pragma unroll
-        for (int i = 0; i < 8; ++i) { const int e = 16 * eb + fr;
-            const LAS unsigned char* rp = T + e * 512 + 8 * (g & 1);
-            lo[i] = *(const LAS u32x2*)(rp + (((4 * i + (g >> 1)) ^ fr) << 4)); hi[i] = *(const LAS u32x2*)(rp + (((4 * i + 2 + (g >> 1)) ^ fr) << 4)); }
-#pragma unroll
-        for (int i = 0; i < 8; ++i) { const u32x4 w = (u32x4){lo[i].x, lo[i].y, hi[i].x, hi[i].y};
-            o = __builtin_amdgcn_mfma_f32_16x16x32_bf16(__builtin_bit_cast(bf16x8, w), pf[i], o, 0, 0, 0); }
-        const u32x2 gt = gts[eb];
-        u32x2 w; w.x = cvt_pk_bf16(o[0] * inv * bf_lo(gt.x), o[1] * inv * bf_hi(gt.x)); w.y = cvt_pk_bf16(o[2] * inv * bf_lo(gt.y), o[3] * inv * bf_hi(gt.y));
-        *(GAS u32x2*)(CAT + (size_t)row * DM + 3072 + h * HD + 16 * eb + 4 * g) = w; }
+    stage_tile256_store(T, vv, F.tid);
+    LDS_WAIT(); __syncthreads();
+#pragma unroll
+    for (int k = 0; k < 8; ++k) {
+        u32x2 wab[2];
+        unsigned ga0, ga1, gb0, gb1;
+        { auto r0 = __builtin_amdgcn_permlane16_swap(gq[k].x, gq[k].z, false, false); auto r1 = __builtin_amdgcn_permlane16_swap(gq[k].y, gq[k].w, false, false);
+          ga0 = r0[0]; gb0 = r0[1]; ga1 = r1[0]; gb1 = r1[1]; }
+#pragma unroll
+        for (int half = 0; half < 2; ++half) { const int eb = 2 * k + half; f32x4 o = (f32x4){0.f, 0.f, 0.f, 0.f};
+            u32x2 lo[8], hi[8];
+#pragma unroll
+            for (int i = 0; i < 8; ++i) { const int e = 16 * eb + fr;
+                const LAS unsigned char* rp = T + e * 512 + 8 * (g & 1);
+                lo[i] = *(const LAS u32x2*)(rp + (((4 * i + (g >> 1)) ^ fr) << 4)); hi[i] = *(const LAS u32x2*)(rp + (((4 * i + 2 + (g >> 1)) ^ fr) << 4)); }
+#pragma unroll
+            for (int i = 0; i < 8; ++i) { const u32x4 w = (u32x4){lo[i].x, lo[i].y, hi[i].x, hi[i].y};
+                o = __builtin_amdgcn_mfma_f32_16x16x32_bf16(__builtin_bit_cast(bf16x8, w), pf[i], o, 0, 0, 0); }
+            const unsigned g0 = half ? gb0 : ga0, g1 = half ? gb1 : ga1;
+            wab[half].x = cvt_pk_bf16(o[0] * inv * bf_lo(g0), o[1] * inv * bf_hi(g0)); wab[half].y = cvt_pk_bf16(o[2] * inv * bf_lo(g1), o[3] * inv * bf_hi(g1)); }
+        auto s0 = __builtin_amdgcn_permlane16_swap(wab[0].x, wab[1].x, false, false); auto s1 = __builtin_amdgcn_permlane16_swap(wab[0].y, wab[1].y, false, false);
+        *(GAS u32x4*)(CAT + (size_t)row * DM + 3072 + h * HD + 32 * k + gcol) = (u32x4){(unsigned)s0[0], (unsigned)s1[0], (unsigned)s0[1], (unsigned)s1[1]}; }
     LDS_WAIT(); __syncthreads();
 }
 __device__ __forceinline__ void attn_sample_head_unit(Frame& F, int unit) {
     const int b = unit >> 2, head = unit & 3;
     unsigned ln = (unsigned)F.lane; asm volatile("" : "+v"(ln));
-    const unsigned hk = ln >> 5, e0 = (ln & 31u) * 8u;
+    const unsigned hk = ln >> 5, e0 = (ln & 31u) * 4u;
     const bf16_t* Q = WSP(bf16_t, WS_Q); const bf16_t* SGC = WSP(bf16_t, WS_SGC); bf16_t* CAT = WSP(bf16_t, WS_CAT);
     LAS float* SL = (LAS float*)F.lds;
     LAS float* OL = (LAS float*)(F.lds + 4096);
     float q[4][8];
 #pragma unroll
-    for (int t = 0; t < 4; ++t) { const u32x4 w = ldg<u32x4>(Q + (size_t)(MP + b * DS + t) * DX + head * HD, e0 * 2u);
-        q[t][0] = bf_lo(w.x); q[t][1] = bf_hi(w.x); q[t][2] = bf_lo(w.y); q[t][3] = bf_hi(w.y); q[t][4] = bf_lo(w.z); q[t][5] = bf_hi(w.z); q[t][6] = bf_lo(w.w); q[t][7] = bf_hi(w.w); }
+    for (int t = 0; t < 4; ++t) { const u32x2 w0 = ldg<u32x2>(Q + (size_t)(MP + b * DS + t) * DX + head * HD, e0 * 2u), w1 = ldg<u32x2>(Q + (size_t)(MP + b * DS + t) * DX + head * HD, (128u + e0) * 2u);
+        q[t][0] = bf_lo(w0.x); q[t][1] = bf_hi(w0.x); q[t][2] = bf_lo(w0.y); q[t][3] = bf_hi(w0.y); q[t][4] = bf_lo(w1.x); q[t][5] = bf_hi(w1.x); q[t][6] = bf_lo(w1.y); q[t][7] = bf_hi(w1.y); }
     const float* Kc = F.in[3] + (size_t)b * NMEM * DX + head * HD + (size_t)(32 * F.wave) * DX;
     const float* Vc = F.in[4] + (size_t)b * NMEM * DX + head * HD + (size_t)(32 * F.wave) * DX;
     const unsigned koff = hk * (DX * 4u) + e0 * 4u;
@@ -896,16 +983,14 @@
     for (int kb = 0; kb < 2; ++kb) {
         f32x4 ka[8], kc[8];
 #pragma unroll
-        for (int j = 0; j < 8; ++j) { const float* pp = Kc + (size_t)(16 * kb + 2 * j) * DX; ka[j] = ldg_nt<f32x4>(pp, koff); kc[j] = ldg_nt<f32x4>(pp, koff + 16u); }
+        for (int j = 0; j < 8; ++j) { const float* pp = Kc + (size_t)(16 * kb + 2 * j) * DX; ka[j] = ldg_nt<f32x4>(pp, koff); kc[j] = ldg_nt<f32x4>(pp, koff + 512u); }
 #pragma unroll
         for (int j = 0; j < 8; ++j) { float d[4];
 #pragma unroll
             for (int t = 0; t < 4; ++t) d[t] = (ka[j].x * q[t][0] + ka[j].y * q[t][1]) + (ka[j].z * q[t][2] + ka[j].w * q[t][3]) + (kc[j].x * q[t][4] + kc[j].y * q[t][5]) + (kc[j].z * q[t][6] + kc[j].w * q[t][7]);
 #pragma unroll
-            for (int t = 0; t < 4; ++t) {
-#pragma unroll
-                for (int o = 1; o < 32; o <<= 1) d[t] += __shfl_xor(d[t], o); }
-            if ((ln & 31u) == 0u) *(LAS f32x4*)(SL + (32 * F.wave + 16 * kb + 2 * j + (int)hk) * 4) = (f32x4){d[0], d[1], d[2], d[3]}; } }
+            for (int t = 0; t < 4; ++t) d[t] = half_sum_dpp(d[t]);
+            if ((ln & 31u) == 31u) *(LAS f32x4*)(SL + (32 * F.wave + 16 * kb + 2 * j + (int)hk) * 4) = (f32x4){d[0], d[1], d[2], d[3]}; } }
     LDS_WAIT(); __syncthreads();
     if (F.wave < 4) { const int st = F.wave; float v[4]; float mx = -3.0e38f;
 #pragma unroll
@@ -928,7 +1013,7 @@
     for (int kb = 0; kb < 2; ++kb) {
         f32x4 va[8], vc[8];
 #pragma unroll
-        for (int j = 0; j < 8; ++j) { const float* pp = Vc + (size_t)(16 * kb + 2 * j) * DX; va[j] = ldg_nt<f32x4>(pp, koff); vc[j] = ldg_nt<f32x4>(pp, koff + 16u); }
+        for (int j = 0; j < 8; ++j) { const float* pp = Vc + (size_t)(16 * kb + 2 * j) * DX; va[j] = ldg_nt<f32x4>(pp, koff); vc[j] = ldg_nt<f32x4>(pp, koff + 512u); }
 #pragma unroll
         for (int j = 0; j < 8; ++j) { const f32x4 pr = *(const LAS f32x4*)(SL + (32 * F.wave + 16 * kb + 2 * j + (int)hk) * 4);
 #pragma unroll
@@ -939,7 +1024,7 @@
         for (int e = 0; e < 8; ++e) o[t][e] += __shfl_xor(o[t][e], 32);
     if (hk == 0u) {
 #pragma unroll
-        for (int t = 0; t < 4; ++t) { LAS float* pp = OL + (F.wave * 4 + t) * 256 + e0; *(LAS f32x4*)pp = (f32x4){o[t][0], o[t][1], o[t][2], o[t][3]}; *(LAS f32x4*)(pp + 4) = (f32x4){o[t][4], o[t][5], o[t][6], o[t][7]}; } }
+        for (int t = 0; t < 4; ++t) { LAS float* pp = OL + (F.wave * 4 + t) * 256 + e0; *(LAS f32x4*)pp = (f32x4){o[t][0], o[t][1], o[t][2], o[t][3]}; *(LAS f32x4*)(pp + 128) = (f32x4){o[t][4], o[t][5], o[t][6], o[t][7]}; } }
     LDS_WAIT(); __syncthreads();
     if (F.tid < 256) { const int t = F.tid >> 6, e = (F.tid & 63) * 4;
         f32x4 a = (f32x4){0.f, 0.f, 0.f, 0.f};
@@ -954,14 +1039,14 @@
 
 constexpr int NAS_UNITS = DB * NH, NAS_FREE_FROM = G1_ALL - 5 * 256;
 constexpr int P2_NAS = 256, P2_NAP = 256, P2_NCV = 256 + MS / 16, P2_NPL = MT / 32;
-__device__ __forceinline__ void p2_mixers(LAS unsigned char* lds) {
+__device__ __forceinline__ void p2_mixers(LAS unsigned char* lds, const ConvW& cw) {
     if ((int)gridDim.x != 256) { Frame F = make_frame(lds); for (int u = F.vcu; u < NAS_UNITS; u += F.G) attn_sample_head_unit(F, u); }
-    { Frame F = make_frame(lds); for (int u = F.vcu; u < P2_NAP; u += F.G) p2_attn_prompt_unit(F, u); }
-    { Frame F = make_frame(lds); for (int bs = (F.vcu + F.G - 64) % F.G; bs < DB; bs += F.G) p2_conv_unit_sample(F, bs); }
+    { Frame F = make_frame(lds); for (int bs = (F.vcu + F.G - 64) % F.G; bs < DB; bs += F.G) p2_conv_unit_sample(F, bs, cw); }
     { Frame F = make_frame(lds); const bool one = (int)gridDim.x == 256;
-      for (int u = F.vcu; u < 256; u += F.G) p2_conv_unit_prompt(F, u, one ? u : -1); }
+      for (int u = F.vcu; u < 256; u += F.G) p2_conv_unit_prompt(F, u, one ? u : -1, cw); }
     { Frame F = make_frame(lds); const bool fused = (int)gridDim.x == 256;
       for (int u = F.vcu; u < 256; u += F.G) p2_poolmix_unit(F, u, fused); }
+    { Frame F = make_frame(lds); for (int u = F.vcu; u < P2_NAP; u += F.G) p2_attn_prompt_unit(F, u); }
     { Frame F = make_frame(lds);
       for (int sidx = ((F.vcu + F.G - 192) % F.G) * NWAVES + F.wave; sidx < 16 * 24; sidx += F.G * NWAVES) p2_pool_sample_task(F, sidx); }
     { Frame F = make_frame(lds); p2_states(F); if ((int)gridDim.x != 256) states_copy_rows(F, F.vcu * NWAVES + F.wave, F.G * NWAVES); }
@@ -1057,14 +1142,14 @@
     }
 };
 
-template <bool SAMPLE> __device__ __forceinline__ void p5_row(Frame& F, int m, float* dst) {
+template <bool SAMPLE, bool PRE = false> __device__ __forceinline__ void p5_row(Frame& F, int m, float* dst, const f32x4* xpre = nullptr) {
     f32x4 v[16];
     const GAS f32x4* x8 = (const GAS f32x4*)((SAMPLE ? F.in[2] + (size_t)(m - MP) * DM : F.in[0] + (size_t)m * DM)) + 2 * F.lane;
     if (!SAMPLE) {
         const GAS u32x4* yr = (const GAS u32x4*)(F.ws + WS_YH + (size_t)m * DM * 2) + F.lane;
         u32x4 w[8];
 #pragma unroll
-        for (int j = 0; j < 8; ++j) { w[j] = yr[64 * j]; v[2 * j] = x8[128 * j]; v[2 * j + 1] = x8[128 * j + 1]; }
+        for (int j = 0; j < 8; ++j) { w[j] = yr[64 * j]; if constexpr (PRE) { v[2 * j] = xpre[2 * j]; v[2 * j + 1] = xpre[2 * j + 1]; } else { v[2 * j] = x8[128 * j]; v[2 * j + 1] = x8[128 * j + 1]; } }
 #pragma unroll
         for (int j = 0; j < 8; ++j) { v[2 * j] += (f32x4){h_lo(w[j].x), h_hi(w[j].x), h_lo(w[j].y), h_hi(w[j].y)}; v[2 * j + 1] += (f32x4){h_lo(w[j].z), h_hi(w[j].z), h_lo(w[j].w), h_hi(w[j].w)}; }
     } else {
@@ -1089,10 +1174,11 @@
 #pragma unroll
     for (int j = 0; j < 8; ++j) { y8[128 * j] = v[2 * j] * rstd * gv[2 * j]; y8[128 * j + 1] = v[2 * j + 1] * rstd * gv[2 * j + 1]; }
 }
-__device__ __forceinline__ void p5_final_norm(Frame& F, float* dst) {
+__device__ __forceinline__ void p5_final_norm(Frame& F, float* dst, const f32x4 (&xpre)[16]) {
     const int gw = F.vcu * NWAVES + F.wave, NGW = F.G * NWAVES;
     for (int r = F.wave * F.G + F.vcu; r < MS; r += NGW) p5_row<true>(F, MP + r, dst);
-    for (int m = gw; m < MP; m += NGW) p5_row<false>(F, m, dst);
+    if (gw < MP) p5_row<false, true>(F, gw, dst, xpre);
+    for (int m = gw + NGW; m < MP; m += NGW) p5_row<false>(F, m, dst);
 }
 
 __global__ void __launch_bounds__(NTHR, 2) hybrid_fwd(Args args) {
@@ -1126,24 +1212,42 @@
     }
     if ((int)blockIdx.x >= NAS_FREE_FROM && (int)gridDim.x == 256) {
         Frame F = make_frame(lds); states_copy_rows(F, ((int)blockIdx.x - NAS_FREE_FROM) * NWAVES + F.wave, (256 - NAS_FREE_FROM) * NWAVES); }
-    xcd_barrier(bar);
-    p2_mixers(lds);
-    xcd_barrier(bar);
-    { Frame F = make_frame(lds);
+    ConvW cw;
+    { const XbState xs = xcd_barrier_arrive(bar);
+      unsigned ln = threadIdx.x & 63u; asm volatile("" : "+v"(ln)); const unsigned wv = threadIdx.x >> 6;
+      const unsigned p = 192u * wv + 2u * ln, q = 192u * wv + 128u + ln; const float* w = args.in[14]; const float* bb = args.in[15];
+#pragma unroll
+      for (int j = 0; j < CW; ++j) { cw.wp[j] = ldg<f32x2>(w + (size_t)j * DCONV, p * 4u); cw.wq[j] = ldg<float>(w + (size_t)j * DCONV, q * 4u); }
+      cw.bp = ldg<f32x2>(bb, p * 4u); cw.bq = ldg<float>(bb, q * 4u);
+      xcd_barrier_wait(bar, xs); }
+    p2_mixers(lds, cw);
+    { const XbState xs = xcd_barrier_arrive(bar);
+      Frame F = make_frame(lds);
       Epi3<0> E{WSP(bf16_t, WS_SGA), WSP(bf16_t, WS_SGB), F.in[13], WSP(bf16_t, WS_CAT)};
       Sched3pw Sw{F.G, (int)blockIdx.x, (const char*)(F.ws + WS_CACT), (const char*)(F.ws + WS_WPW)};
-      pg8::gemm_phase<Epi3<0>, Sched3pw, true, true>(F.lds, DCONV, DCONV, Sw, E); }
+      pg8::prestage_B(F.lds, DCONV, Sw);
+      xcd_barrier_wait(bar, xs);
+      pg8::gemm_phase<Epi3<0>, Sched3pw, true, true, true>(F.lds, DCONV, DCONV, Sw, E); }
     { Frame F = make_frame(lds);
       Epi3<1> E{WSP(bf16_t, WS_SGA), WSP(bf16_t, WS_SGB), F.in[13], WSP(bf16_t, WS_CAT)};
       Sched3pl Sp{F.G, (int)((blockIdx.x + 52) % F.G), (const char*)(F.ws + WS_POOLED), (const char*)(F.ws + WS_WPOOL)};
       pg8::gemm_phase<Epi3<1>, Sched3pl, true, true>(F.lds, DPOOL, PGRP, Sp, E); }
-    xcd_barrier(bar);
-    { Frame F = make_frame(lds);
+    { const XbState xs = xcd_barrier_arrive(bar);
+      Frame F = make_frame(lds);
       Sched4 S{F.G, (int)blockIdx.x, (const char*)(F.ws + WS_CAT), (const char*)(F.ws + WS_WOUT)};
       Epi4 E{(unsigned short*)(F.ws + WS_YH), (unsigned short*)(F.ws + WS_SLAB)};
-      pg8::gemm_phase<Epi4, Sched4, true, true>(F.lds, DM, DM, S, E); }
-    xcd_barrier(bar);
-    { Frame F = make_frame(lds); p5_final_norm(F, F.out + O_Y); }
+      pg8::prestage_B(F.lds, DM, S);
+      xcd_barrier_wait(bar, xs);
+      pg8::gemm_phase<Epi4, Sched4, true, true, true>(F.lds, DM, DM, S, E); }
+    f32x4 xpre[16];
+    { const XbState xs = xcd_barrier_arrive(bar);
+      const int bx0 = (int)blockIdx.x, G0 = (int)gridDim.x, vcu0 = (G0 % 8 == 0) ? (bx0 % 8) * (G0 / 8) + bx0 / 8 : bx0;
+      const int gw0 = vcu0 * NWAVES + (int)(threadIdx.x >> 6); unsigned ln = threadIdx.x & 63u; asm volatile("" : "+v"(ln));
+      const float* xr = args.in[0] + (size_t)(gw0 < MP ? gw0 : 0) * DM;
+#pragma unroll
+      for (int j = 0; j < 8; ++j) { xpre[2 * j] = ldg<f32x4>(xr, (128u * j + 2u * ln) * 16u); xpre[2 * j + 1] = ldg<f32x4>(xr, (128u * j + 2u * ln + 1u) * 16u); }
+      xcd_barrier_wait(bar, xs); }
+    { Frame F = make_frame(lds); p5_final_norm(F, F.out + O_Y, xpre); }
 }
 
 extern "C" void kernel_launch(void* const* d_in, const int* in_sizes, int n_in, void* d_out, int out_size, void* d_ws, size_t ws_size, hipStream_t stream) {
```

Result: faster. 1.058 ms (-3.2%).
